# Performance work log

Hardware: AMD Instinct MI355X
Metric: run time of the kernel (lower is better)

## Reference

```python
"""Hybrid autoregressive decoder trunk: DEPTH post-norm (DeepNorm) layers.
Each layer, with alpha = (2*DEPTH)^(1/4):
  x <- LN1(alpha*x + 0.5*SwiGLU_1(x))                         (macaron half-step FFN)
  p  = x @ W_in   (one combined projection, columns partitioned among head groups)
  x <- LN2(alpha*x + concat[RWKV7(p_A), MultiScalePool(p_B), NSA(p_C)] @ W_out)
  x <- LN3(alpha*x + 0.5*SwiGLU_2(x))                         (macaron half-step FFN)
All token mixers are causal. Input x: (BATCH, SEQ, D_MODEL) float32.
Output: (BATCH, SEQ, D_MODEL).
"""
import numpy as np
import jax
import jax.numpy as jnp
from jax import lax

D_MODEL = 2048
BATCH = 4
SEQ = 4096
DEPTH = 4

F32 = jnp.float32
HEAD_DIM = 64
D_MIX = D_MODEL
D_RWKV = (3 * D_MIX) // 8
D_POOL = D_MIX // 4
D_NSA = D_MIX - D_RWKV - D_POOL
RW_HEADS = D_RWKV // HEAD_DIM
RW_DECAY_LORA = 64
RW_A_LORA = 64
RW_GATE_LORA = 128
RW_GN_EPS = 64e-5
RW_COLS = 3 * D_RWKV + RW_DECAY_LORA + RW_A_LORA + RW_GATE_LORA
RW_SPLITS = (D_RWKV, 2 * D_RWKV, 3 * D_RWKV, 3 * D_RWKV + RW_DECAY_LORA,
             3 * D_RWKV + RW_DECAY_LORA + RW_A_LORA)
POOL_WINDOWS = (2, 4, 8, 16)
POOL_GROUP = D_POOL // 4
NSA_HEADS = D_NSA // HEAD_DIM
NSA_KV_HEADS = 3
NSA_GQA = NSA_HEADS // NSA_KV_HEADS
NSA_KV = NSA_KV_HEADS * HEAD_DIM
NSA_COLS = D_NSA + 6 * NSA_KV + 3 * NSA_HEADS
NSA_SPLITS = (D_NSA, D_NSA + NSA_KV, D_NSA + 2 * NSA_KV, D_NSA + 3 * NSA_KV,
              D_NSA + 4 * NSA_KV, D_NSA + 5 * NSA_KV, D_NSA + 6 * NSA_KV)
CMP_BLOCK = 32
CMP_STRIDE = 16
CMP_HIDDEN = 256
SEL_BLOCK = 64
SEL_TOPK = 16
FORCE_SCORE = 1e9
WINDOW = 512
Q_BLOCK = 128
SEL_Q_CHUNK = 64
ROPE_THETA = 500000.0
ROPE_DIM = HEAD_DIM // 4
D_FF = ((8 * D_MODEL // 3 + 127) // 128) * 128
IN_COLS = RW_COLS + D_POOL + NSA_COLS
ALPHA = (2 * DEPTH) ** 0.25
BETA = (8 * DEPTH) ** -0.25
LN_EPS = 1e-5


def layer_norm(x, g, b):
    xf = x.astype(F32)
    mu = xf.mean(-1, keepdims=True)
    var = jnp.square(xf - mu).mean(-1, keepdims=True)
    return ((xf - mu) * lax.rsqrt(var + LN_EPS) * g + b).astype(x.dtype)


def swiglu(x, w_up, w_down):
    a, b = jnp.split(x @ w_up, 2, axis=-1)
    return (jax.nn.silu(a) * b) @ w_down


def token_shift(t):
    return jnp.pad(t[:, :-1], ((0, 0), (1, 0), (0, 0)))


def partial_rope(x, pos):
    half = ROPE_DIM // 2
    inv_freq = ROPE_THETA ** (-jnp.arange(half, dtype=F32) / half)
    ang = pos.astype(F32)[:, None] * inv_freq
    cos, sin = jnp.cos(ang)[:, None, :], jnp.sin(ang)[:, None, :]
    x1, x2, xp = x[..., :half], x[..., half:ROPE_DIM], x[..., ROPE_DIM:]
    rot = jnp.concatenate([x1 * cos - x2 * sin, x2 * cos + x1 * sin], axis=-1)
    return jnp.concatenate([rot.astype(x.dtype), xp], axis=-1)


def masked_softmax(s, mask):
    s = jnp.where(mask, s.astype(F32), -jnp.inf)
    m = jnp.max(s, axis=-1, keepdims=True)
    m = jnp.where(jnp.isfinite(m), m, 0.0)
    e = jnp.where(mask, jnp.exp(s - m), 0.0)
    return e / jnp.maximum(e.sum(-1, keepdims=True), jnp.finfo(F32).tiny)


def rwkv7_mix(p, mu, w0, w2, a0, a2, g2, k_k, k_a, r_k, gn_g, gn_b):
    """RWKV-7 time mixing. p: (B, S, RW_COLS) -> (B, S, D_RWKV)."""
    B, S, _ = p.shape
    dt = p.dtype
    p = p + (token_shift(p) - p) * mu
    r, k, v, wl, al, gl = jnp.split(p, RW_SPLITS, axis=-1)
    w = -jax.nn.softplus(-(w0 + jnp.tanh(wl) @ w2).astype(F32)) - 0.5
    decay = jnp.exp(-jnp.exp(w))
    a = jax.nn.sigmoid((a0 + al @ a2).astype(F32))
    g = jax.nn.sigmoid(gl) @ g2

    def heads(t):
        return t.astype(F32).reshape(B, S, RW_HEADS, HEAD_DIM)

    kk = heads(k * k_k)
    kk = kk / jnp.maximum(jnp.linalg.norm(kk, axis=-1, keepdims=True), 1e-12)
    k_mod = k.astype(F32) * (1.0 + (a - 1.0) * k_a)
    r_h, k_h, v_h, w_h, a_h = heads(r), heads(k_mod), heads(v), heads(decay), heads(a)

    def step(state, inp):
        r_t, w_t, k_t, v_t, kk_t, a_t = inp
        sa = jnp.einsum('bhvk,bhk->bhv', state, kk_t)
        state = (state * w_t[:, :, None, :]
                 - sa[..., None] * (kk_t * a_t)[:, :, None, :]
                 + v_t[..., :, None] * k_t[..., None, :])
        return state, jnp.einsum('bhvk,bhk->bhv', state, r_t)

    xs = tuple(jnp.moveaxis(t, 1, 0) for t in (r_h, w_h, k_h, v_h, kk, a_h))
    state0 = jnp.zeros((B, RW_HEADS, HEAD_DIM, HEAD_DIM), F32)
    _, y = lax.scan(step, state0, xs)
    y = jnp.moveaxis(y, 0, 1)
    ym = y.mean(-1, keepdims=True)
    yv = jnp.square(y - ym).mean(-1, keepdims=True)
    y = ((y - ym) * lax.rsqrt(yv + RW_GN_EPS)).reshape(B, S, D_RWKV) * gn_g + gn_b
    bonus = (jnp.sum(r_h * k_h * r_k, axis=-1, keepdims=True) * v_h).reshape(B, S, D_RWKV)
    return ((y + bonus) * g).astype(dt)


def pool_mix(p, pool_w, pool_b, pool_scale):
    """Causal multi-scale pooling. p: (B, S, D_POOL) -> (B, S, D_POOL)."""
    B, S, _ = p.shape
    n_g = len(POOL_WINDOWS)
    pf = p.astype(F32).reshape(B, S, n_g, POOL_GROUP)
    cs = jnp.cumsum(pf, axis=1)
    t1 = jnp.arange(1, S + 1, dtype=F32)
    pooled = []
    for gi, win in enumerate(POOL_WINDOWS):
        c = cs[:, :, gi]
        lagged = jnp.pad(c, ((0, 0), (win, 0), (0, 0)))[:, :S]
        count = jnp.minimum(t1, float(win))[None, :, None]
        pooled.append((c - lagged) / count - pf[:, :, gi])
    z = jnp.stack(pooled, axis=2)
    z = jnp.einsum('bsgc,gcd->bsgd', z, pool_w) + pool_b.reshape(n_g, POOL_GROUP)
    z = z * pool_scale.reshape(n_g, POOL_GROUP)
    return z.reshape(B, S, D_POOL).astype(p.dtype)


def compress(blocks, pe, w1, w2):
    h = jnp.einsum('bnlhd,ldf->bnhf', blocks + pe[:, None, :], w1)
    return jax.nn.gelu(h) @ w2


def nsa_mix(p, pos, cmp_pe_k, cmp_pe_v, cmp_k_w1, cmp_k_w2, cmp_v_w1, cmp_v_w2, gate_b):
    """Native sparse attention. p: (B, S, NSA_COLS) -> (B, S, D_NSA)."""
    B, S, _ = p.shape
    dt = p.dtype
    q, kc, vc, ks, vs, kw, vw, gl = jnp.split(p, NSA_SPLITS, axis=-1)
    kv_shape = (B, S, NSA_KV_HEADS, HEAD_DIM)
    q = partial_rope(q.reshape(B, S, NSA_HEADS, HEAD_DIM), pos)
    q = q.reshape(B, S, NSA_KV_HEADS, NSA_GQA, HEAD_DIM) * (HEAD_DIM ** -0.5)
    kc, vc, vs, vw = (t.reshape(kv_shape) for t in (kc, vc, vs, vw))
    ks = partial_rope(ks.reshape(kv_shape), pos)
    kw = partial_rope(kw.reshape(kv_shape), pos)
    gates = jax.nn.sigmoid((gl + gate_b).astype(F32)).reshape(B, S, NSA_KV_HEADS, NSA_GQA, 3)

    n_cmp = (S - CMP_BLOCK) // CMP_STRIDE + 1
    cmp_start = np.arange(n_cmp) * CMP_STRIDE
    cmp_idx = cmp_start[:, None] + np.arange(CMP_BLOCK)[None, :]
    cmp_end = cmp_start + CMP_BLOCK - 1
    k_cmp = compress(kc[:, cmp_idx], cmp_pe_k, cmp_k_w1, cmp_k_w2)
    v_cmp = compress(vc[:, cmp_idx], cmp_pe_v, cmp_v_w1, cmp_v_w2)
    k_cmp = partial_rope(k_cmp, jnp.asarray(cmp_end))
    s_cmp = jnp.einsum('bshgd,bnhd->bshgn', q, k_cmp)
    mask_cmp = (jnp.asarray(cmp_end)[None, :] <= pos[:, None])[None, :, None, None, :]
    p_cmp = masked_softmax(s_cmp, mask_cmp)
    o_cmp = jnp.einsum('bshgn,bnhd->bshgd', p_cmp.astype(dt), v_cmp)

    n_sel = S // SEL_BLOCK
    k_sel = min(SEL_TOPK, n_sel)
    sel_start = np.arange(n_sel) * SEL_BLOCK
    overlap = np.clip(np.minimum(cmp_start[:, None] + CMP_BLOCK, sel_start[None, :] + SEL_BLOCK)
                      - np.maximum(cmp_start[:, None], sel_start[None, :]), 0, None) / CMP_BLOCK
    imp = jnp.einsum('bshgn,nj->bshj', p_cmp, jnp.asarray(overlap, F32))
    blk = jnp.arange(n_sel)[None, :]
    cur = (pos // SEL_BLOCK)[:, None]
    forced = (blk == 0) | (blk == cur) | (blk == cur - 1)
    score = jnp.where(forced[None, :, None, :], FORCE_SCORE, imp)
    score = jnp.where((blk <= cur)[None, :, None, :], score, -jnp.inf)
    top_val, top_idx = lax.top_k(score, k_sel)
    top_ok = top_val > -jnp.inf
    ks_blk = ks.reshape(B, n_sel, SEL_BLOCK, NSA_KV_HEADS, HEAD_DIM).transpose(0, 3, 1, 2, 4)
    vs_blk = vs.reshape(B, n_sel, SEL_BLOCK, NSA_KV_HEADS, HEAD_DIM).transpose(0, 3, 1, 2, 4)
    nc = S // SEL_Q_CHUNK
    b_ix = jnp.arange(B)[:, None, None, None]
    h_ix = jnp.arange(NSA_KV_HEADS)[None, None, :, None]
    tok = jnp.arange(SEL_BLOCK)

    def chunk_first(t):
        return jnp.moveaxis(t.reshape(B, nc, SEL_Q_CHUNK, *t.shape[2:]), 1, 0)

    def sel_chunk(args):
        qc, idx, ok, qpos = args
        kg = ks_blk[b_ix, h_ix, idx]
        vg = vs_blk[b_ix, h_ix, idx]
        kpos = idx[..., None] * SEL_BLOCK + tok
        mask = ok[..., None] & (kpos <= qpos[None, :, None, None, None])
        s = jnp.einsum('bchgd,bchkld->bchgkl', qc, kg)
        pr = masked_softmax(s.reshape(*s.shape[:4], -1), mask.reshape(*mask.shape[:3], 1, -1))
        return jnp.einsum('bchgn,bchnd->bchgd', pr.astype(dt),
                          vg.reshape(*vg.shape[:3], -1, HEAD_DIM))

    o_sel = lax.map(sel_chunk, (chunk_first(q), chunk_first(top_idx), chunk_first(top_ok),
                                pos.reshape(nc, SEL_Q_CHUNK)))
    o_sel = jnp.moveaxis(o_sel, 0, 1).reshape(B, S, NSA_KV_HEADS, NSA_GQA, HEAD_DIM)

    n_qb = S // Q_BLOCK
    span = WINDOW + Q_BLOCK
    win_idx = np.arange(n_qb)[:, None] * Q_BLOCK + np.arange(span)[None, :]
    pad = ((0, 0), (WINDOW, 0), (0, 0), (0, 0))
    kb = jnp.pad(kw, pad)[:, win_idx]
    vb = jnp.pad(vw, pad)[:, win_idx]
    kpos = (win_idx - WINDOW)[:, None, :]
    qpos = np.arange(S).reshape(n_qb, Q_BLOCK)[:, :, None]
    mask_w = (kpos >= 0) & (kpos <= qpos) & (kpos > qpos - WINDOW)
    qb = q.reshape(B, n_qb, Q_BLOCK, NSA_KV_HEADS, NSA_GQA, HEAD_DIM)
    s_w = jnp.einsum('bnqhgd,bnkhd->bnhgqk', qb, kb)
    p_w = masked_softmax(s_w, jnp.asarray(mask_w)[None, :, None, None])
    o_win = jnp.einsum('bnhgqk,bnkhd->bnqhgd', p_w.astype(dt), vb)
    o_win = o_win.reshape(B, S, NSA_KV_HEADS, NSA_GQA, HEAD_DIM)

    o = gates[..., 0:1] * o_cmp + gates[..., 1:2] * o_sel + gates[..., 2:3] * o_win
    return o.reshape(B, S, D_NSA).astype(dt)


def setup_inputs(seed: int = 0) -> dict:
    key = jax.random.key(seed)
    keys = iter(jax.random.split(key, 48))
    L = DEPTH

    def nrm(shape, scale):
        return scale * jax.random.normal(next(keys), shape, F32)

    def unif(shape, lo, hi):
        return jax.random.uniform(next(keys), shape, F32, lo, hi)

    return {
        "x": nrm((BATCH, SEQ, D_MODEL), 1.0),
        "ffn1_w_up": nrm((L, D_MODEL, 2 * D_FF), D_MODEL ** -0.5),
        "ffn1_w_down": nrm((L, D_FF, D_MODEL), BETA * D_FF ** -0.5),
        "ln1_g": 1.0 + nrm((L, D_MODEL), 0.02),
        "ln1_b": nrm((L, D_MODEL), 0.02),
        "w_in": nrm((L, D_MODEL, IN_COLS), D_MODEL ** -0.5),
        "rw_mu": unif((L, RW_COLS), 0.0, 1.0),
        "rw_w0": unif((L, D_RWKV), -6.0, -1.0),
        "rw_w2": nrm((L, RW_DECAY_LORA, D_RWKV), RW_DECAY_LORA ** -0.5),
        "rw_a0": nrm((L, D_RWKV), 0.1),
        "rw_a2": nrm((L, RW_A_LORA, D_RWKV), RW_A_LORA ** -0.5),
        "rw_g2": nrm((L, RW_GATE_LORA, D_RWKV), RW_GATE_LORA ** -0.5),
        "rw_k_k": 0.85 + nrm((L, D_RWKV), 0.02),
        "rw_k_a": 1.0 + nrm((L, D_RWKV), 0.02),
        "rw_r_k": nrm((L, RW_HEADS, HEAD_DIM), 0.1),
        "rw_gn_g": 1.0 + nrm((L, D_RWKV), 0.02),
        "rw_gn_b": nrm((L, D_RWKV), 0.02),
        "pool_w": nrm((L, len(POOL_WINDOWS), POOL_GROUP, POOL_GROUP), POOL_GROUP ** -0.5),
        "pool_b": nrm((L, D_POOL), 0.02),
        "pool_scale": 1.0 + nrm((L, D_POOL), 0.1),
        "nsa_cmp_pe_k": nrm((L, CMP_BLOCK, HEAD_DIM), 0.02),
        "nsa_cmp_pe_v": nrm((L, CMP_BLOCK, HEAD_DIM), 0.02),
        "nsa_cmp_k_w1": nrm((L, CMP_BLOCK, HEAD_DIM, CMP_HIDDEN), (CMP_BLOCK * HEAD_DIM) ** -0.5),
        "nsa_cmp_k_w2": nrm((L, CMP_HIDDEN, HEAD_DIM), CMP_HIDDEN ** -0.5),
        "nsa_cmp_v_w1": nrm((L, CMP_BLOCK, HEAD_DIM, CMP_HIDDEN), (CMP_BLOCK * HEAD_DIM) ** -0.5),
        "nsa_cmp_v_w2": nrm((L, CMP_HIDDEN, HEAD_DIM), CMP_HIDDEN ** -0.5),
        "nsa_gate_b": nrm((L, 3 * NSA_HEADS), 0.1),
        "w_out": nrm((L, D_MIX, D_MODEL), BETA * D_MIX ** -0.5),
        "ln2_g": 1.0 + nrm((L, D_MODEL), 0.02),
        "ln2_b": nrm((L, D_MODEL), 0.02),
        "ffn2_w_up": nrm((L, D_MODEL, 2 * D_FF), D_MODEL ** -0.5),
        "ffn2_w_down": nrm((L, D_FF, D_MODEL), BETA * D_FF ** -0.5),
        "ln3_g": 1.0 + nrm((L, D_MODEL), 0.02),
        "ln3_b": nrm((L, D_MODEL), 0.02),
    }


def reference(x, ffn1_w_up, ffn1_w_down, ln1_g, ln1_b, w_in, rw_mu, rw_w0, rw_w2, rw_a0,
              rw_a2, rw_g2, rw_k_k, rw_k_a, rw_r_k, rw_gn_g, rw_gn_b, pool_w, pool_b,
              pool_scale, nsa_cmp_pe_k, nsa_cmp_pe_v, nsa_cmp_k_w1, nsa_cmp_k_w2,
              nsa_cmp_v_w1, nsa_cmp_v_w2, nsa_gate_b, w_out, ln2_g, ln2_b, ffn2_w_up,
              ffn2_w_down, ln3_g, ln3_b):
    pos = jnp.arange(x.shape[1])
    for l in range(DEPTH):
        x = layer_norm(ALPHA * x + 0.5 * swiglu(x, ffn1_w_up[l], ffn1_w_down[l]), ln1_g[l], ln1_b[l])
        p = x @ w_in[l]
        p_rw, p_pool, p_nsa = jnp.split(p, (RW_COLS, RW_COLS + D_POOL), axis=-1)
        y_rw = rwkv7_mix(p_rw, rw_mu[l], rw_w0[l], rw_w2[l], rw_a0[l], rw_a2[l], rw_g2[l],
                         rw_k_k[l], rw_k_a[l], rw_r_k[l], rw_gn_g[l], rw_gn_b[l])
        y_pool = pool_mix(p_pool, pool_w[l], pool_b[l], pool_scale[l])
        y_nsa = nsa_mix(p_nsa, pos, nsa_cmp_pe_k[l], nsa_cmp_pe_v[l], nsa_cmp_k_w1[l],
                        nsa_cmp_k_w2[l], nsa_cmp_v_w1[l], nsa_cmp_v_w2[l], nsa_gate_b[l])
        y = jnp.concatenate([y_rw, y_pool, y_nsa], axis=-1) @ w_out[l]
        x = layer_norm(ALPHA * x + y, ln2_g[l], ln2_b[l])
        x = layer_norm(ALPHA * x + 0.5 * swiglu(x, ffn2_w_up[l], ffn2_w_down[l]), ln3_g[l], ln3_b[l])
    return x
```

## Files before the change

### kernel.hip

```cpp
#include <hip/hip_runtime.h>
#include <cstdio>
#include <cstdint>
namespace pg8 {
#define PG8_LAS __attribute__((address_space(3)))
typedef unsigned short bf16_t;
typedef short bf16x8 __attribute__((ext_vector_type(8)));
typedef float f32x4 __attribute__((ext_vector_type(4)));
typedef unsigned u32x4 __attribute__((ext_vector_type(4)));
constexpr int BM = 256, BK = 64, HALF = 128, HTB = HALF * BK * 2  , STAGE_BYTES = 8 * HTB, NXCD = 8, WGM = 8;

__host__ __device__ __forceinline__ int lds_byte(int r, int c) { const int st = (r >> 4) * 2 + (c >> 5), rr = r & 15, cc = c & 31, ob = rr * 64 + cc * 2; return st * 1024 + (ob ^ (((ob >> 9) & 1) << 5)); }
__host__ __device__ __forceinline__ void stage_rc(int b, int& R, int& C) { const int st = b / 1024, sb = b % 1024, swz = sb ^ (((sb >> 9) & 1) << 5); R = (st >> 1) * 16 + swz / 64; C = (st & 1) * 32 + (swz % 64) / 2; }
__host__ __device__ __forceinline__ int perm32(int rho) { const int n = rho >> 4, i = rho & 15; return 8 * (i >> 2) + 4 * n + (i & 3); }

struct Unit { int pm, pn; };
struct Gemm { const bf16_t* A; const bf16_t* Bt; int M, N, K; };

struct StaticOrder {
    int nM, nN, nwg, G, c;
    __host__ __device__ void init(int M, int N, int G_, int c_) { nM = M / BM; nN = N / BM; nwg = nM * nN; G = G_; c = c_; }
    __host__ __device__ bool next(int i, Unit& u) const {
        const long L = (long)i * G + c; if (L >= nwg) return false;
        int wgid = (int)L; { const int q = nwg / NXCD, r = nwg % NXCD, xcd = wgid % NXCD, off = wgid / NXCD; wgid = (xcd < r ? xcd * (q + 1) : r * (q + 1) + (xcd - r) * q) + off; }
        const int nig = WGM * nN, gid = wgid / nig, fm = gid * WGM, gsz = (nM - fm) < WGM ? (nM - fm) : WGM;
        u.pm = fm + ((wgid % nig) % gsz); u.pn = (wgid % nig) / gsz; return true;
    }
    __device__ __forceinline__ void a_ready(const Unit&) const {}
    __device__ __forceinline__ void done(const Unit&) const {}
};

__device__ __forceinline__ unsigned cvt_pk_bf16(float lo, float hi) { unsigned r; asm volatile("v_cvt_pk_bf16_f32 %0, %1, %2" : "=v"(r) : "v"(lo), "v"(hi)); return r; }
typedef float f32x2 __attribute__((ext_vector_type(2)));
struct EpiSwiGLU {
    static constexpr bool PERM = true, AFTER_DRAIN = false;
    bf16_t* H; int ldh;
    __device__ __forceinline__ void operator()(const f32x4 (&acc)[2][2][4][2], const Unit& u, int wr, int wc, int fr, int fq) const {
        const int row0 = u.pm * BM + wr * 64 + fr, col0 = u.pn * HALF + wc * 32 + 8 * fq;
#pragma unroll
        for (int ai = 0; ai < 2; ++ai)
#pragma unroll
            for (int m = 0; m < 4; ++m) { bf16_t* rowp = H + (size_t)(row0 + ai * HALF + m * 16) * ldh + col0;
                float hv[8];
#pragma unroll
                for (int n = 0; n < 2; ++n)
#pragma unroll
                    for (int i = 0; i < 4; ++i) { const float a = acc[ai][0][m][n][i], b = acc[ai][1][m][n][i];
                        const float e = __builtin_amdgcn_exp2f(a * -1.44269504089f); hv[n * 4 + i] = a * __builtin_amdgcn_rcpf(1.0f + e) * b; }
                u32x4 w; w.x = cvt_pk_bf16(hv[0], hv[1]); w.y = cvt_pk_bf16(hv[2], hv[3]); w.z = cvt_pk_bf16(hv[4], hv[5]); w.w = cvt_pk_bf16(hv[6], hv[7]);
                *(u32x4*)rowp = w; }
    }
};
struct EpiResid {
    static constexpr bool PERM = false, AFTER_DRAIN = false;
    const float* X; float* Y; int ldc; float alpha, s;
    __device__ __forceinline__ void operator()(const f32x4 (&acc)[2][2][4][2], const Unit& u, int wr, int wc, int fr, int fq) const {
        const int row0 = u.pm * BM + wr * 64 + fr, col0 = u.pn * BM + wc * 32 + 4 * fq;
#pragma unroll
        for (int ai = 0; ai < 2; ++ai)
#pragma unroll
            for (int m = 0; m < 4; ++m) { const size_t off = (size_t)(row0 + ai * HALF + m * 16) * ldc + col0;
#pragma unroll
                for (int bj = 0; bj < 2; ++bj)
#pragma unroll
                    for (int n = 0; n < 2; ++n) { const f32x4 xv = *(const f32x4*)(X + off + bj * HALF + n * 16); *(f32x4*)(Y + off + bj * HALF + n * 16) = xv * alpha + acc[ai][bj][m][n] * s; }
                asm volatile("" ::: "memory"); }
    }
};
struct EpiF32 {
    static constexpr bool PERM = false, AFTER_DRAIN = false;
    float* C; int ldc;
    __device__ __forceinline__ void operator()(const f32x4 (&acc)[2][2][4][2], const Unit& u, int wr, int wc, int fr, int fq) const {
        const int row0 = u.pm * BM + wr * 64 + fr, col0 = u.pn * BM + wc * 32 + 4 * fq;
#pragma unroll
        for (int ai = 0; ai < 2; ++ai)
#pragma unroll
            for (int m = 0; m < 4; ++m) { float* rowp = C + (size_t)(row0 + ai * HALF + m * 16) * ldc + col0;
#pragma unroll
                for (int bj = 0; bj < 2; ++bj)
#pragma unroll
                    for (int n = 0; n < 2; ++n) *(f32x4*)(rowp + bj * HALF + n * 16) = acc[ai][bj][m][n]; }
    }
};

template <class Epi, class Sched, bool ALIGN_EPI = false, bool SP2 = false>
__device__ __forceinline__ void gemm_phase(PG8_LAS unsigned char* lds, const Gemm g, const Sched& S, const Epi& E) {
    int tid_ = threadIdx.x; asm volatile("" : "+v"(tid_));
    const int tid = tid_, wid = __builtin_amdgcn_readfirstlane(tid >> 6), lane = tid & 63, wr = wid >> 2, wc = wid & 3, fr = lane & 15, fq = lane >> 4;
    const int K = g.K, nt = K / BK;
    unsigned voffA[2], voffB[2];
#pragma unroll
    for (int i = 0; i < 2; ++i) { int R, C; stage_rc(tid * 16 + i * 8192, R, C); const int Rb = Epi::PERM ? ((R & ~31) + perm32(R & 31)) : R;
        voffA[i] = (unsigned)(R * K + C) * 2u; voffB[i] = (unsigned)(Rb * K + C) * 2u; }
    const size_t kstep = (size_t)(BK * 2);
    const size_t hstep = (size_t)HALF * K * 2;
    const size_t tstep = 2 * hstep;
    const unsigned ldsw = (unsigned)wid * 1024u;
    const int aoff = lds_byte(wr * 64 + fr, fq * 8), boff = lds_byte(wc * 32 + fr, fq * 8);
#define PG8_SA(b, h) (((b) * 2 + (h)) * HTB)
#define PG8_SB(b, h) ((4 + (b) * 2 + (h)) * HTB)
#define PG8_STAGE(bufoff, gbase, voff) do { _Pragma("unroll") for (int _i = 0; _i < 2; ++_i) \
        __builtin_amdgcn_global_load_lds((const unsigned*)((const char*)(gbase) + (voff)[_i]), (PG8_LAS unsigned*)(lds + (bufoff) + ldsw + _i * 8192), 16, 0, 0); } while (0)
#define PG8_LDA(dst, b, h) do { _Pragma("unroll") for (int m = 0; m < 4; ++m) _Pragma("unroll") for (int k = 0; k < 2; ++k) dst[m][k] = *(const PG8_LAS bf16x8*)(lds + PG8_SA(b, h) + aoff + m * 2048 + k * 1024); } while (0)
#define PG8_LDB(dst, b, h) do { _Pragma("unroll") for (int n = 0; n < 2; ++n) _Pragma("unroll") for (int k = 0; k < 2; ++k) dst[n][k] = *(const PG8_LAS bf16x8*)(lds + PG8_SB(b, h) + boff + n * 2048 + k * 1024); } while (0)
#define PG8_MMA(ai, bj, At, Bt) do { __builtin_amdgcn_s_setprio(1); _Pragma("unroll") for (int m = 0; m < 4; ++m) _Pragma("unroll") for (int n = 0; n < 2; ++n) _Pragma("unroll") for (int k = 0; k < 2; ++k) \
        acc[ai][bj][m][n] = __builtin_amdgcn_mfma_f32_16x16x32_bf16(Bt[n][k], At[m][k], acc[ai][bj][m][n], 0, 0, 0); __builtin_amdgcn_s_setprio(0); } while (0)
#define PG8_WAIT_V(n) asm volatile("s_waitcnt vmcnt(" #n ")" ::: "memory")
#define PG8_WAIT_L(n) asm volatile("s_waitcnt lgkmcnt(" #n ")" ::: "memory")
#define PG8_BAR __builtin_amdgcn_s_barrier()
#define PG8_SCHED __builtin_amdgcn_sched_barrier(0)
    Unit cur, nxt; int ui = 0;
    if (!S.next(0, cur)) return;
    f32x4 acc[2][2][4][2];
#pragma unroll
    for (int a = 0; a < 2; ++a)
#pragma unroll
        for (int b = 0; b < 2; ++b)
#pragma unroll
            for (int m = 0; m < 4; ++m)
#pragma unroll
                for (int n = 0; n < 2; ++n) acc[a][b][m][n] = (f32x4){0.f, 0.f, 0.f, 0.f};
    bf16x8 At[4][2], B0[2][2], B1[2][2];
    const char* cA = (const char*)g.A + (size_t)cur.pm * tstep; const char* cB = (const char*)g.Bt + (size_t)cur.pn * tstep;
    S.a_ready(cur);
    if constexpr (SP2) {
        PG8_STAGE(PG8_SB(0, 0), cB, voffB); PG8_STAGE(PG8_SB(0, 1), cB + hstep, voffB); PG8_STAGE(PG8_SA(0, 0), cA, voffA); PG8_STAGE(PG8_SA(0, 1), cA + hstep, voffA);
        if (wr == 1) PG8_BAR;
        PG8_WAIT_V(2); PG8_BAR;
        PG8_STAGE(PG8_SB(1, 0), cB + kstep, voffB); PG8_STAGE(PG8_SA(1, 0), cA + kstep, voffA); PG8_STAGE(PG8_SB(1, 1), cB + hstep + kstep, voffB);
        PG8_WAIT_V(6); PG8_BAR;
    } else {
        PG8_STAGE(PG8_SB(0, 0), cB, voffB); PG8_STAGE(PG8_SA(0, 0), cA, voffA); PG8_STAGE(PG8_SB(0, 1), cB + hstep, voffB); PG8_STAGE(PG8_SA(0, 1), cA + hstep, voffA);
        if (wr == 1) PG8_BAR;
        PG8_WAIT_V(4); PG8_BAR;
        PG8_STAGE(PG8_SB(1, 0), cB + kstep, voffB); PG8_STAGE(PG8_SA(1, 0), cA + kstep, voffA); PG8_STAGE(PG8_SB(1, 1), cB + hstep + kstep, voffB);
        PG8_WAIT_V(6); PG8_BAR;
    }
    for (;;) {
        const bool has_next = S.next(ui + 1, nxt);
        const char* nA = has_next ? (const char*)g.A + (size_t)nxt.pm * tstep : cA; const char* nB = has_next ? (const char*)g.Bt + (size_t)nxt.pn * tstep : cB;
        for (int t = 0; t < nt; t += 2) {
            const bool last = (t == nt - 2);
            const char* a1 = cA + (size_t)(t + 1) * kstep;
            const char* a2 = last ? nA : cA + (size_t)(t + 2) * kstep; const char* b2 = last ? nB : cB + (size_t)(t + 2) * kstep;
            const char* a3 = a2 + kstep; const char* b3 = b2 + kstep;
            if (last && has_next) S.a_ready(nxt);
            if constexpr (SP2) {
            PG8_LDB(B0, 0, 0); PG8_LDB(B1, 0, 1); PG8_SCHED; PG8_LDA(At, 0, 0); PG8_STAGE(PG8_SA(1, 1), a1 + hstep, voffA);
            PG8_WAIT_V(8); PG8_WAIT_L(0); PG8_BAR; PG8_MMA(0, 0, At, B0); PG8_MMA(0, 1, At, B1); PG8_BAR; PG8_SCHED;
            PG8_LDA(At, 0, 1); PG8_STAGE(PG8_SB(0, 0), b2, voffB); PG8_STAGE(PG8_SB(0, 1), b2 + hstep, voffB); PG8_STAGE(PG8_SA(0, 0), a2, voffA);
            PG8_WAIT_V(8); PG8_WAIT_L(0); PG8_BAR; PG8_MMA(1, 0, At, B0); PG8_MMA(1, 1, At, B1); PG8_BAR; PG8_SCHED;
            PG8_LDB(B0, 1, 0); PG8_LDB(B1, 1, 1); PG8_SCHED; PG8_LDA(At, 1, 0); PG8_STAGE(PG8_SA(0, 1), a2 + hstep, voffA);
            PG8_WAIT_V(8); PG8_WAIT_L(0); PG8_BAR; PG8_MMA(0, 0, At, B0); PG8_MMA(0, 1, At, B1); PG8_BAR; PG8_SCHED;
            PG8_LDA(At, 1, 1); PG8_STAGE(PG8_SB(1, 0), b3, voffB); PG8_STAGE(PG8_SB(1, 1), b3 + hstep, voffB); PG8_STAGE(PG8_SA(1, 0), a3, voffA);
            PG8_WAIT_V(8); PG8_WAIT_L(0); PG8_BAR; PG8_MMA(1, 0, At, B0); PG8_MMA(1, 1, At, B1); PG8_BAR; PG8_SCHED;
            } else {
            PG8_LDB(B0, 0, 0); PG8_SCHED; PG8_LDA(At, 0, 0); PG8_STAGE(PG8_SA(1, 1), a1 + hstep, voffA);
            PG8_WAIT_L(8); PG8_BAR; PG8_WAIT_L(0); PG8_MMA(0, 0, At, B0); PG8_BAR; PG8_SCHED;
            PG8_LDB(B1, 0, 1); PG8_STAGE(PG8_SB(0, 0), b2, voffB);
            PG8_BAR; PG8_WAIT_L(0); PG8_MMA(0, 1, At, B1); PG8_BAR;
            PG8_LDA(At, 0, 1); PG8_STAGE(PG8_SA(0, 0), a2, voffA);
            PG8_BAR; PG8_WAIT_L(0); PG8_MMA(1, 0, At, B0); PG8_BAR; PG8_SCHED;
            PG8_STAGE(PG8_SB(0, 1), b2 + hstep, voffB);
            PG8_WAIT_V(6); PG8_BAR; PG8_MMA(1, 1, At, B1); PG8_BAR;
            PG8_LDB(B0, 1, 0); PG8_SCHED; PG8_LDA(At, 1, 0); PG8_STAGE(PG8_SA(0, 1), a2 + hstep, voffA);
            PG8_WAIT_L(8); PG8_BAR; PG8_WAIT_L(0); PG8_MMA(0, 0, At, B0); PG8_BAR; PG8_SCHED;
            PG8_LDB(B1, 1, 1); PG8_STAGE(PG8_SB(1, 0), b3, voffB);
            PG8_BAR; PG8_WAIT_L(0); PG8_MMA(0, 1, At, B1); PG8_BAR;
            PG8_LDA(At, 1, 1); PG8_STAGE(PG8_SA(1, 0), a3, voffA);
            PG8_BAR; PG8_WAIT_L(0); PG8_MMA(1, 0, At, B0); PG8_BAR; PG8_SCHED;
            PG8_STAGE(PG8_SB(1, 1), b3 + hstep, voffB);
            PG8_WAIT_V(6); PG8_BAR; PG8_MMA(1, 1, At, B1); PG8_BAR;
            }
        }
        if constexpr (ALIGN_EPI) { if (wr == 0) PG8_BAR; }
        if constexpr (!Epi::AFTER_DRAIN) { E(acc, cur, wr, wc, fr, fq); S.done(cur); }
        if (!has_next) break;
#pragma unroll
        for (int a = 0; a < 2; ++a)
#pragma unroll
            for (int b = 0; b < 2; ++b)
#pragma unroll
                for (int m = 0; m < 4; ++m)
#pragma unroll
                    for (int n = 0; n < 2; ++n) acc[a][b][m][n] = (f32x4){0.f, 0.f, 0.f, 0.f};
        cur = nxt; cA = nA; cB = nB; ++ui;
        if constexpr (ALIGN_EPI) { if (wr == 1) PG8_BAR; }
    }
    PG8_WAIT_V(0);
    if constexpr (!ALIGN_EPI) { if (wr == 0) PG8_BAR; }
    PG8_BAR;
    if constexpr (Epi::AFTER_DRAIN) { E.fused(acc, cur, wr, wc, fr, fq, lds, wid, lane); S.done(cur); }
#undef PG8_SA
#undef PG8_SB
#undef PG8_STAGE
#undef PG8_LDA
#undef PG8_LDB
#undef PG8_MMA
#undef PG8_WAIT_V
#undef PG8_WAIT_L
#undef PG8_BAR
#undef PG8_SCHED
}
}

constexpr int NWAVES = 8, NTHR = 512;
constexpr int NB = 4, SEQ = 4096, DM = 2048, MTOK = NB * SEQ, NLAYER = 4;
constexpr int DFF = 5504, NUP = 2 * DFF;
constexpr int INC = 5028, INP = 5120;
constexpr int DRW = 768, RWC = 2560, PO_POOL = 2560, DPOOL = 512, PO_NSA = 3072;
constexpr int PO_Q = PO_NSA, PO_KC = PO_NSA + 768, PO_VC = PO_KC + 192, PO_KS = PO_VC + 192, PO_VS = PO_KS + 192, PO_KW = PO_VS + 192, PO_VW = PO_KW + 192, PO_GL = PO_VW + 192;
static_assert(PO_GL + 36 == INC, "W_in column map");
constexpr int NCMP = 255, NCMPP = 256;
constexpr float ALPHA = 1.6817928305074290f;
constexpr float LN_EPS = 1e-5f, GN_EPS = 64e-5f;
constexpr int NPH = 1 + 13 * NLAYER;

constexpr size_t MiB = 1u << 20;
constexpr size_t WS_CTL = 0, CTL_ZERO_BYTES = 1 * MiB;
constexpr size_t WS_ROPE = 1 * MiB;
constexpr size_t WS_KC = 2 * MiB, WS_VC = 2 * MiB + 512 * 1024;
constexpr size_t WS_SC = 3 * MiB;
constexpr size_t WS_WUP1 = 8 * MiB, WS_WDN1 = 51 * MiB, WS_WIN = WS_WDN1 + 21 * MiB + 512 * 1024, WS_WOUT = WS_WIN + 20 * MiB, WS_WUP2 = WS_WOUT + 8 * MiB, WS_WDN2 = WS_WUP2 + 43 * MiB;
constexpr size_t WS_XB = 165 * MiB;
static_assert(WS_WDN2 + (size_t)DM * DFF * 2 <= WS_XB, "weights map");
constexpr size_t WS_CAT = 229 * MiB;
constexpr size_t WS_QR = 293 * MiB;
constexpr size_t WS_KS = 317 * MiB, WS_KW = 323 * MiB, WS_VS = 329 * MiB, WS_VW = 335 * MiB;
constexpr size_t WS_P = 341 * MiB;
constexpr size_t WS_H = 661 * MiB;
constexpr size_t WS_Y = 833 * MiB;
constexpr size_t WS_SV = WS_H;
constexpr size_t SV_STRIDE = 48 * MiB;
static_assert(WS_SV + 6 * SV_STRIDE <= WS_Y + 128 * MiB, "scan overlay");
constexpr size_t WS_G = 961 * MiB, WS_YS = 1009 * MiB;
constexpr size_t WS_VST = 1057 * MiB, WS_VWT = 1063 * MiB;
constexpr size_t WS_VCT = 6 * MiB;
constexpr size_t WS_SW = 1069 * MiB;
constexpr size_t WS_W2T = WS_SW, WS_A2T = WS_W2T + 768 * 64 * 2, WS_G2T = WS_A2T + 768 * 64 * 2, WS_PWT = WS_G2T + 768 * 128 * 2;
constexpr size_t WS_W1T = WS_PWT + 4 * 128 * 128 * 2, WS_W2CT = WS_W1T + 2 * 256 * 2048 * 2, WS_CBIAS = WS_W2CT + 2 * 64 * 256 * 2;
constexpr size_t WS_END = 1073 * MiB;
static_assert(WS_CBIAS + 2 * 256 * 4 <= WS_END, "small weights map");

constexpr int LDS_SCRATCH = 147456;
constexpr int LDS_BYTES = LDS_SCRATCH + 1024, MISC_OFF = LDS_SCRATCH + 320;

#define GAS __attribute__((address_space(1)))
#define LAS __attribute__((address_space(3)))
typedef unsigned short bf16;
typedef float f32x4 __attribute__((ext_vector_type(4)));
typedef float f32x2 __attribute__((ext_vector_type(2)));
typedef unsigned u32x4 __attribute__((ext_vector_type(4)));
typedef unsigned u32x2 __attribute__((ext_vector_type(2)));
#define LDS_WAIT() asm volatile("s_waitcnt lgkmcnt(0)" ::: "memory")
__device__ __forceinline__ unsigned f2bf(float f) { unsigned u = __builtin_bit_cast(unsigned, f); return (u + 0x7fffu + ((u >> 16) & 1u)) >> 16; }
__device__ __forceinline__ unsigned pk2(float lo, float hi) { return f2bf(lo) | (f2bf(hi) << 16); }
__device__ __forceinline__ float bf2f(unsigned short b) { return __builtin_bit_cast(float, ((unsigned)b) << 16); }
__device__ __forceinline__ float wave_sum(float v) {
#pragma unroll
    for (int o = 1; o < 64; o <<= 1) v += __shfl_xor(v, o);
    return v;
}
__device__ __forceinline__ float wave_max(float v) {
#pragma unroll
    for (int o = 1; o < 64; o <<= 1) v = fmaxf(v, __shfl_xor(v, o));
    return v;
}
__device__ __forceinline__ float sigmoidf_(float x) { return 1.0f / (1.0f + expf(-x)); }
template <int CTRL> __device__ __forceinline__ float dpp_f(float v) { return __builtin_bit_cast(float, __builtin_amdgcn_update_dpp(0, __builtin_bit_cast(int, v), CTRL, 0xF, 0xF, true)); }
__device__ __forceinline__ float row16_sum(float v) {
    v += dpp_f<0xB1>(v); v += dpp_f<0x4E>(v); v += dpp_f<0x141>(v); v += dpp_f<0x140>(v); return v;
}

#define XB_TMO      128
#define XB_XCNT(j)  (256  + 64 * (j))
#define XB_XSUB(j)  (1280 + 64 * (j))
#define XB_XGEN(j)  (2304 + 64 * (j))
#define XB_TOP      3328
#define XB_TOPGEN   3392
#define XCD_BAR_WORDS 3456
#define XB_SPIN_CAP (1u << 18)

__device__ __forceinline__ unsigned xb_ld(unsigned* p)              { return __hip_atomic_load(p, __ATOMIC_RELAXED, __HIP_MEMORY_SCOPE_AGENT); }
__device__ __forceinline__ unsigned xb_add(unsigned* p, unsigned v) { return __hip_atomic_fetch_add(p, v, __ATOMIC_RELAXED, __HIP_MEMORY_SCOPE_AGENT); }
__device__ __forceinline__ unsigned xb_xcc_id() { return (unsigned)__builtin_amdgcn_s_getreg((3 << 11) | 20) & 0xFu; }
#define XB_SPIN(cond, bar) do { unsigned _sp = 0; while (cond) { __builtin_amdgcn_s_sleep(1); \
    if ((++_sp & 255u) == 0u) { if (xb_ld(&(bar)[XB_TMO])) break; if (_sp > XB_SPIN_CAP) { atomicAdd(&(bar)[XB_TMO], 1u); break; } } } } while (0)

struct XcdBarrier {
    unsigned* bar; unsigned x;
    volatile LAS unsigned* st;
};

__device__ __forceinline__ XcdBarrier xcd_barrier_post(unsigned* bar, volatile LAS unsigned* st) {
    XcdBarrier b; b.bar = bar; b.x = xb_xcc_id(); b.st = st;
    if (threadIdx.x == 0) (void)xb_add(&bar[XB_XCNT(b.x)], 1u);
    return b;
}
__device__ __forceinline__ void xcd_barrier_complete(unsigned* bar, unsigned x, unsigned& nloc, unsigned& nx) {
    const unsigned G = gridDim.x * gridDim.y * gridDim.z;
    unsigned sum, cnt, mine, sp = 0u;
    for (;;) {
        sum = 0u; cnt = 0u; mine = 0u;
#pragma unroll
        for (unsigned j = 0; j < 16; ++j) { const unsigned c = xb_ld(&bar[XB_XCNT(j)]); sum += c; cnt += (c > 0u) ? 1u : 0u; mine = (j == x) ? c : mine; }
        if (sum == G) break;
        __builtin_amdgcn_s_sleep(1);
        if ((++sp & 255u) == 0u) { if (xb_ld(&bar[XB_TMO])) break; if (sp > XB_SPIN_CAP) { atomicAdd(&bar[XB_TMO], 1u); break; } }
    }
    nloc = mine > 0u ? mine : 1u; nx = cnt > 0u ? cnt : 1u;
}

__device__ __forceinline__ void xcd_barrier(const XcdBarrier& b) {
    asm volatile("s_waitcnt vmcnt(0)" ::: "memory");
    __syncthreads();
    if (threadIdx.x == 0) {
        unsigned* bar = b.bar;
        __builtin_amdgcn_s_waitcnt(0);
        unsigned nloc = b.st[0], nx = b.st[1];
        if (nloc == 0u) { xcd_barrier_complete(bar, b.x, nloc, nx); b.st[0] = nloc; b.st[1] = nx; }
        const unsigned old = xb_add(&bar[XB_XSUB(b.x)], 1u);
        const unsigned gen = old / nloc;
        if (old + 1u == (gen + 1u) * nloc) {
            __builtin_amdgcn_fence(__ATOMIC_RELEASE, "agent");
            asm volatile("s_waitcnt vmcnt(0)" ::: "memory");
            const unsigned og = xb_add(&bar[XB_TOP], 1u);
            const unsigned tg = og / nx;
            if (og + 1u == (tg + 1u) * nx) xb_add(&bar[XB_TOPGEN], 1u);
            else XB_SPIN(xb_ld(&bar[XB_TOPGEN]) == tg, bar);
            __builtin_amdgcn_fence(__ATOMIC_ACQUIRE, "agent");
            xb_add(&bar[XB_XGEN(b.x)], 1u);
            asm volatile("s_waitcnt vmcnt(0)" ::: "memory");
        } else {
            XB_SPIN(xb_ld(&bar[XB_XGEN(b.x)]) == gen, bar);
            __builtin_amdgcn_fence(__ATOMIC_ACQUIRE, "agent");
            asm volatile("s_waitcnt vmcnt(0)" ::: "memory");
        }
    }
    __syncthreads();
}

struct Args { const float* in[34]; float* out; unsigned char* ws; int ph_lo, ph_hi; };
__device__ __forceinline__ int opaque0() { int z = 0; asm volatile("" : "+s"(z)); return z; }
#define OPQ_S(x) asm volatile("" : "+s"(x))
#define OPQ_SI(x) do { (x) = __builtin_amdgcn_readfirstlane(x); asm volatile("" : "+s"(x)); } while (0)
#define OPQ_V(x) asm volatile("" : "+v"(x))
#define INPTR(a, idx) ((a).in[(idx) + opaque0()])
enum { I_X = 0, I_UP1, I_DN1, I_LN1G, I_LN1B, I_WIN, I_MU, I_W0, I_W2, I_A0, I_A2, I_G2, I_KK, I_KA, I_RK, I_GNG, I_GNB, I_PW, I_PB, I_PS, I_PEK, I_PEV, I_CK1, I_CK2, I_CV1, I_CV2, I_GB, I_WOUT, I_LN2G, I_LN2B, I_UP2, I_DN2, I_LN3G, I_LN3B };

__device__ __forceinline__ void transpose_item(const float* W, int K, int Nsrc, bf16* WT, int dst0, LAS float* scr, int k0, int n0, int lane) {
    const int n = n0 + (lane & 31); const bool ok = n < Nsrc;
#pragma unroll 8
    for (int i = 0; i < 32; ++i) { const int kk = 2 * i + (lane >> 5); scr[kk * 33 + (lane & 31)] = ok ? W[(size_t)(k0 + kk) * Nsrc + n] : 0.f; }
    LDS_WAIT();
    const int c = lane & 7;
#pragma unroll
    for (int j = 0; j < 4; ++j) { const int nn = (lane >> 3) + 8 * j; const LAS float* s = scr + (8 * c) * 33 + nn;
        u32x4 o; o.x = pk2(s[0 * 33], s[1 * 33]); o.y = pk2(s[2 * 33], s[3 * 33]); o.z = pk2(s[4 * 33], s[5 * 33]); o.w = pk2(s[6 * 33], s[7 * 33]);
        *(u32x4*)(WT + (size_t)(dst0 + nn) * K + k0 + 8 * c) = o; }
    LDS_WAIT();
}
__device__ __forceinline__ int up_dst_row(int n0) { return n0 < DFF ? 256 * (n0 / 128) + (n0 % 128) : 256 * ((n0 - DFF) / 128) + 128 + ((n0 - DFF) % 128); }

__device__ __forceinline__ void phase_wconv(const Args& a, int l, LAS unsigned char* lds, int gw, int NGW, int wave, int lane) {
    OPQ_SI(gw); OPQ_SI(wave); OPQ_V(lane);
    LAS float* scr = (LAS float*)(lds + wave * 16384);
    unsigned char* ws = a.ws + opaque0();
    constexpr int I_UP = (DM / 64) * (NUP / 32), I_DN = (DFF / 64) * (DM / 32), I_IN = (DM / 64) * (INP / 32), I_OUT = (DM / 64) * (DM / 32);
    constexpr int NIT = 2 * I_UP + 2 * I_DN + I_IN + I_OUT + 24 + 24 + 48 + 32 + 512 + 16;
    for (int it = gw; it < NIT; it += NGW) {
        int r = it;
        if (r < 2 * I_UP) { const int which = r / I_UP; r -= which * I_UP; const int nblk = NUP / 32, kb = r / nblk, nb = r % nblk;
            const float* W = a.in[which ? I_UP2 : I_UP1] + (size_t)l * DM * NUP; bf16* WT = (bf16*)(ws + (which ? WS_WUP2 : WS_WUP1));
            transpose_item(W, DM, NUP, WT, up_dst_row(32 * nb), scr, 64 * kb, 32 * nb, lane); continue; }
        r -= 2 * I_UP;
        if (r < 2 * I_DN) { const int which = r / I_DN; r -= which * I_DN; const int nblk = DM / 32, kb = r / nblk, nb = r % nblk;
            const float* W = a.in[which ? I_DN2 : I_DN1] + (size_t)l * DFF * DM; bf16* WT = (bf16*)(ws + (which ? WS_WDN2 : WS_WDN1));
            transpose_item(W, DFF, DM, WT, 32 * nb, scr, 64 * kb, 32 * nb, lane); continue; }
        r -= 2 * I_DN;
        if (r < I_IN) { const int nblk = INP / 32, kb = r / nblk, nb = r % nblk;
            transpose_item(INPTR(a, I_WIN) + (size_t)l * DM * INC, DM, INC, (bf16*)(ws + WS_WIN), 32 * nb, scr, 64 * kb, 32 * nb, lane); continue; }
        r -= I_IN;
        if (r < I_OUT) { const int nblk = DM / 32, kb = r / nblk, nb = r % nblk;
            transpose_item(INPTR(a, I_WOUT) + (size_t)l * DM * DM, DM, DM, (bf16*)(ws + WS_WOUT), 32 * nb, scr, 64 * kb, 32 * nb, lane); continue; }
        r -= I_OUT;
        if (r < 24) { transpose_item(INPTR(a, I_W2) + (size_t)l * 64 * DRW, 64, DRW, (bf16*)(ws + WS_W2T), 32 * r, scr, 0, 32 * r, lane); continue; } r -= 24;
        if (r < 24) { transpose_item(INPTR(a, I_A2) + (size_t)l * 64 * DRW, 64, DRW, (bf16*)(ws + WS_A2T), 32 * r, scr, 0, 32 * r, lane); continue; } r -= 24;
        if (r < 48) { const int kb = r / 24, nb = r % 24; transpose_item(INPTR(a, I_G2) + (size_t)l * 128 * DRW, 128, DRW, (bf16*)(ws + WS_G2T), 32 * nb, scr, 64 * kb, 32 * nb, lane); continue; } r -= 48;
        if (r < 32) { const int gi = r >> 3, q = r & 7, kb = q >> 2, nb = q & 3; transpose_item(INPTR(a, I_PW) + ((size_t)l * 4 + gi) * 128 * 128, 128, 128, (bf16*)(ws + WS_PWT) + gi * 128 * 128, 32 * nb, scr, 64 * kb, 32 * nb, lane); continue; } r -= 32;
        if (r < 512) { const int ten = r >> 8, q = r & 255, kb = q >> 3, nb = q & 7; transpose_item(INPTR(a, ten ? I_CV1 : I_CK1) + (size_t)l * 2048 * 256, 2048, 256, (bf16*)(ws + WS_W1T) + (size_t)ten * 256 * 2048, 32 * nb, scr, 64 * kb, 32 * nb, lane); continue; } r -= 512;
        { const int ten = r >> 3, q = r & 7, kb = q >> 1, nb = q & 1; transpose_item(INPTR(a, ten ? I_CV2 : I_CK2) + (size_t)l * 256 * 64, 256, 64, (bf16*)(ws + WS_W2CT) + (size_t)ten * 64 * 256, 32 * nb, scr, 64 * kb, 32 * nb, lane); }
    }
    if (gw / NWAVES == NGW / NWAVES - 1) { const int tid2 = wave * 64 + lane, ten = tid2 >> 8, f = tid2 & 255;
        const float* pe = INPTR(a, ten ? I_PEV : I_PEK) + (size_t)l * 2048; const float* w1 = INPTR(a, ten ? I_CV1 : I_CK1) + (size_t)l * 2048 * 256 + f; float acc = 0.f;
        for (int k = 0; k < 2048; ++k) acc = fmaf(pe[k], w1[(size_t)k * 256], acc);
        ((float*)(ws + WS_CBIAS))[ten * 256 + f] = acc; }
}

__device__ __forceinline__ void phase_prologue(const Args& a, int gtid, int NGT) {
    OPQ_V(gtid);
    const f32x4* x4 = (const f32x4*)INPTR(a, I_X); u32x2* xb = (u32x2*)(a.ws + WS_XB);
    for (size_t i = gtid; i < (size_t)MTOK * DM / 4; i += NGT) { const f32x4 v = x4[i]; u32x2 o; o.x = pk2(v.x, v.y); o.y = pk2(v.z, v.w); xb[i] = o; }
    f32x2* rope = (f32x2*)(a.ws + WS_ROPE);
    for (int i = gtid; i < SEQ * 8; i += NGT) { const int s = i >> 3, k = i & 7;
        const float inv = powf(500000.0f, -(float)k * 0.125f); const float ang = (float)s * inv;
        const double ad = (double)ang; const double q = __builtin_rint(ad * 0.15915494309189535); const double rr = ad - q * 6.283185307179586;
        const float rf = (float)rr; rope[i] = (f32x2){cosf(rf), sinf(rf)}; }
}

__device__ __forceinline__ void phase_ln(const float* Y, const float* g, const float* b, float* X, bf16* XB, int gw, int NGW, int lane) {
    OPQ_SI(gw); OPQ_V(lane);
    f32x4 gv[8], bv[8];
#pragma unroll
    for (int j = 0; j < 8; ++j) { gv[j] = ((const f32x4*)g)[64 * j + lane]; bv[j] = ((const f32x4*)b)[64 * j + lane]; }
    for (int m = gw; m < MTOK; m += NGW) {
        const f32x4* yr = (const f32x4*)(Y + (size_t)m * DM) + lane; f32x4 v[8]; float s = 0.f;
#pragma unroll
        for (int j = 0; j < 8; ++j) { v[j] = yr[64 * j]; s += (v[j].x + v[j].y) + (v[j].z + v[j].w); }
        const float mean = wave_sum(s) * (1.f / DM); float s2 = 0.f;
#pragma unroll
        for (int j = 0; j < 8; ++j) { v[j] = v[j] - mean; s2 += (v[j].x * v[j].x + v[j].y * v[j].y) + (v[j].z * v[j].z + v[j].w * v[j].w); }
        const float rstd = 1.f / sqrtf(wave_sum(s2) * (1.f / DM) + LN_EPS);
        f32x4* xr = (f32x4*)(X + (size_t)m * DM) + lane; u32x2* xb = (u32x2*)(XB + (size_t)m * DM) + lane;
#pragma unroll
        for (int j = 0; j < 8; ++j) { const f32x4 o = v[j] * rstd * gv[j] + bv[j]; xr[64 * j] = o; u32x2 w; w.x = pk2(o.x, o.y); w.y = pk2(o.z, o.w); xb[64 * j] = w; }
    }
}


typedef float f32x16 __attribute__((ext_vector_type(16)));
typedef short bf16x8 __attribute__((ext_vector_type(8)));
#define MFMA32(a, b, c) __builtin_amdgcn_mfma_f32_32x32x16_bf16((a), (b), (c), 0, 0, 0)
#define WSYNC() asm volatile("s_waitcnt lgkmcnt(0)" ::: "memory")
__device__ __forceinline__ void half_swap(float x, float& lo, float& hi) { float a = x, b = x; asm volatile("s_nop 1\n\tv_permlane32_swap_b32 %0, %1" : "+v"(a), "+v"(b)); lo = a; hi = b; }
__device__ __forceinline__ float half_max(float x) { float lo, hi; half_swap(x, lo, hi); return fmaxf(lo, hi); }
__device__ __forceinline__ float half_sum(float x) { float lo, hi; half_swap(x, lo, hi); return lo + hi; }
__device__ __forceinline__ float other_half(float x, int h) { float lo, hi; half_swap(x, lo, hi); return h ? lo : hi; }
__device__ __forceinline__ unsigned cvtpk(float lo, float hi) { unsigned r; asm volatile("v_cvt_pk_bf16_f32 %0, %1, %2" : "=v"(r) : "v"(lo), "v"(hi)); return r; }
__device__ __forceinline__ float half32_sum(float v) { v = row16_sum(v); float a = v, b = v; asm volatile("s_nop 1\n\tv_permlane16_swap_b32 %0, %1" : "+v"(a), "+v"(b)); return a + b; }
__device__ __forceinline__ int vt_pos(int k) { return 16 * ((k >> 2) & 1) + 8 * (k >> 4) + 4 * ((k >> 3) & 1) + (k & 3); }

#ifndef M1_PREFETCH
#define M1_PREFETCH 1
#endif
constexpr int XP = 264, ZP = 520, HP = 264;
__device__ __forceinline__ bf16x8 lds_frag(const LAS bf16* p) { return *(const LAS bf16x8*)p; }
__device__ __forceinline__ bf16x8 cvt8(const f32x4 a, const f32x4 b) { u32x4 w; w.x = cvtpk(a.x, a.y); w.y = cvtpk(a.z, a.w); w.z = cvtpk(b.x, b.y); w.w = cvtpk(b.z, b.w); return __builtin_bit_cast(bf16x8, w); }
__device__ __forceinline__ void phase_m1(const Args& a, int l, LAS unsigned char* lds, int bid, int G, int tid, int wave, int lane) {
    OPQ_SI(bid); OPQ_V(tid); OPQ_SI(wave); lane = tid & 63;
    unsigned char* ws = a.ws + opaque0(); const float* P = (const float*)(ws + WS_P);
    const int r = lane & 31, h = lane >> 5;
    const f32x2* rope = (const f32x2*)(ws + WS_ROPE);
    for (int unit = bid; unit < MTOK / 64; unit += G) {
        const int t0 = unit * 64, b = t0 >> 12, s0 = t0 & (SEQ - 1);
        LAS bf16* XL = (LAS bf16*)lds;
        LAS bf16* ZL = (LAS bf16*)(lds + 64 * XP * 2);
        { const float* mu = INPTR(a, I_MU) + (size_t)l * RWC;
            for (int i = tid; i < 64 * 256; i += NTHR) { const int tt = i >> 8, j = i & 255, col = 2304 + j; const int m = t0 + tt;
                const float pc = P[(size_t)m * INP + col]; const float pp = (s0 + tt) > 0 ? P[(size_t)(m - 1) * INP + col] : 0.f; const float v = pc + (pp - pc) * mu[col];
                const float f = j < 64 ? tanhf(v) : (j < 128 ? v : sigmoidf_(v)); XL[tt * XP + j] = (bf16)f2bf(f); }
            {
                const int ch = tid, gi = ch >> 7, win = 2 << gi; const float* pp = P + (size_t)t0 * INP + PO_POOL + ch; float sum = 0.f;
                for (int j = 1; j < win; ++j) if (s0 - j >= 0) sum += pp[-(ptrdiff_t)j * INP];
#pragma unroll 8
                for (int tt = 0; tt < 64; ++tt) { const int s = s0 + tt; const float cur = pp[(size_t)tt * INP]; sum += cur; const int cnt = (s + 1) < win ? (s + 1) : win;
                    ZL[tt * ZP + ch] = (bf16)f2bf(sum / (float)cnt - cur); if (s - win + 1 >= 0) sum -= pp[((ptrdiff_t)tt - win + 1) * INP]; } } }
        __syncthreads();
        {
            const float* mu = INPTR(a, I_MU) + (size_t)l * RWC; const float* w0 = INPTR(a, I_W0) + (size_t)l * DRW; const float* a0 = INPTR(a, I_A0) + (size_t)l * DRW;
            const float* k_k = INPTR(a, I_KK) + (size_t)l * DRW; const float* k_a = INPTR(a, I_KA) + (size_t)l * DRW; const float* r_k = INPTR(a, I_RK) + (size_t)l * DRW;
            const bf16* W2T = (const bf16*)(ws + WS_W2T); const bf16* A2T = (const bf16*)(ws + WS_A2T); const bf16* G2T = (const bf16*)(ws + WS_G2T);
            float* vKK = (float*)(ws + WS_SV); float* vWR = (float*)(ws + WS_SV + SV_STRIDE); float* vW = (float*)(ws + WS_SV + 2 * SV_STRIDE);
            float* vKM = (float*)(ws + WS_SV + 3 * SV_STRIDE); float* vBB = (float*)(ws + WS_SV + 4 * SV_STRIDE); float* vV = (float*)(ws + WS_SV + 5 * SV_STRIDE);
            float* vG = (float*)(ws + WS_G); float* SC = (float*)(ws + WS_SC);
#pragma unroll 1
            for (int jj = 0; jj < 3; ++jj) {
                const int job = wave + 8 * jj, hd = job >> 1, th = job & 1;
                f32x16 aU[2], aA[2];
#pragma unroll
                for (int t = 0; t < 2; ++t)
#pragma unroll
                    for (int i = 0; i < 16; ++i) { aU[t][i] = 0.f; aA[t][i] = 0.f; }
                const LAS bf16* xa = XL + (32 * th + r) * XP + 8 * h;
#pragma unroll
                for (int ks = 0; ks < 4; ++ks) { const bf16x8 xt = lds_frag(xa + 16 * ks), xl = lds_frag(xa + 64 + 16 * ks);
#pragma unroll
                    for (int t = 0; t < 2; ++t) { const int c = hd * 64 + 32 * t + r;
                        aU[t] = MFMA32(xt, *(const bf16x8*)(W2T + (size_t)c * 64 + 16 * ks + 8 * h), aU[t]);
                        aA[t] = MFMA32(xl, *(const bf16x8*)(A2T + (size_t)c * 64 + 16 * ks + 8 * h), aA[t]); } }
                float pmr[2], pmk[2], pmv[2], pw0[2], pa0[2], pkk[2], pka[2], prk[2];
#pragma unroll
                for (int t = 0; t < 2; ++t) { const int c = hd * 64 + 32 * t + r; pmr[t] = mu[c]; pmk[t] = mu[768 + c]; pmv[t] = mu[1536 + c]; pw0[t] = w0[c]; pa0[t] = a0[c]; pkk[t] = k_k[c]; pka[t] = k_a[c]; prk[t] = r_k[c]; }
                const int lo_p = 4 * h * INP + hd * 64 + r, lo_s = 4 * h * DRW + hd * 64 + r;
                float ld[2][12];
#define M1_LOADROW(buf, i) do { int mr_ = t0 + 32 * th + ((i) & 3) + 8 * ((i) >> 2); OPQ_SI(mr_); const bool first_ = (s0 + 32 * th + ((i) & 3) + 8 * ((i) >> 2) + 4 * h) == 0; \
        const float* pc_ = P + (size_t)mr_ * INP; const float* pp_ = pc_ - INP; _Pragma("unroll") for (int t = 0; t < 2; ++t) { const int o = lo_p + 32 * t; \
        buf[6 * t + 0] = pc_[o]; buf[6 * t + 1] = pc_[o + 768]; buf[6 * t + 2] = pc_[o + 1536]; buf[6 * t + 3] = first_ ? 0.f : pp_[o]; buf[6 * t + 4] = first_ ? 0.f : pp_[o + 768]; buf[6 * t + 5] = first_ ? 0.f : pp_[o + 1536]; } } while (0)
                M1_LOADROW(ld[0], 0);
#pragma unroll
                for (int i = 0; i < 16; ++i) {
#if M1_PREFETCH
                    if (i + 1 < 16) M1_LOADROW(ld[(i + 1) & 1], i + 1);
#else
                    if (i > 0) M1_LOADROW(ld[i & 1], i);
#endif
                    int mrow = t0 + 32 * th + (i & 3) + 8 * (i >> 2); OPQ_SI(mrow);
                    float rr[2], kv[2], vv[2], dec[2], av[2], kr[2], km[2];
                    float ss = 0.f, s1 = 0.f, s2 = 0.f, s3 = 0.f;
#pragma unroll
                    for (int t = 0; t < 2; ++t) { const float* L = ld[i & 1] + 6 * t;
                        const float rc = L[0], kc = L[1], vc = L[2], rp = L[3], kp = L[4], vp = L[5];
                        rr[t] = rc + (rp - rc) * pmr[t]; kv[t] = kc + (kp - kc) * pmk[t]; vv[t] = vc + (vp - vc) * pmv[t];
                        const float uu = pw0[t] + aU[t][i]; const float z = -uu; const float sp = z > 20.f ? z : log1pf(expf(z)); dec[t] = expf(-expf(-sp - 0.5f));
                        av[t] = sigmoidf_(pa0[t] + aA[t][i]);
                        kr[t] = kv[t] * pkk[t]; km[t] = kv[t] * (1.0f + (av[t] - 1.0f) * pka[t]);
                        ss += kr[t] * kr[t]; s1 += kr[t] * av[t] * rr[t]; s2 += km[t] * rr[t]; s3 += rr[t] * km[t] * prk[t]; }
                    ss = half32_sum(ss); s1 = half32_sum(s1); s2 = half32_sum(s2); s3 = half32_sum(s3);
                    const float invn = 1.0f / fmaxf(sqrtf(ss), 1e-12f);
                    const size_t ro = (size_t)mrow * DRW;
#pragma unroll
                    for (int t = 0; t < 2; ++t) { const int o = lo_s + 32 * t; const float kk = kr[t] * invn;
                        (vKK + ro)[o] = kk; (vWR + ro)[o] = dec[t] * rr[t]; (vW + ro)[o] = dec[t]; (vKM + ro)[o] = km[t]; (vBB + ro)[o] = kk * av[t]; (vV + ro)[o] = vv[t]; }
                    if (r == 0) *(f32x4*)(SC + ((size_t)mrow * 12 + hd) * 4 + 4 * h * 48) = (f32x4){s1 * invn, s2, s3, 0.f};
                    asm volatile("" ::: "memory");
                }
#undef M1_LOADROW
                { f32x16 aG[2];
#pragma unroll
                    for (int t = 0; t < 2; ++t)
#pragma unroll
                        for (int i = 0; i < 16; ++i) aG[t][i] = 0.f;
#pragma unroll
                    for (int ks = 0; ks < 8; ++ks) { const bf16x8 xg = lds_frag(xa + 128 + 16 * ks);
#pragma unroll
                        for (int t = 0; t < 2; ++t) { const int c = hd * 64 + 32 * t + r; aG[t] = MFMA32(xg, *(const bf16x8*)(G2T + (size_t)c * 128 + 16 * ks + 8 * h), aG[t]); } }
#pragma unroll
                    for (int i = 0; i < 16; ++i) { int mrow = t0 + 32 * th + (i & 3) + 8 * (i >> 2); OPQ_SI(mrow); float* gp = vG + (size_t)mrow * DRW;
#pragma unroll
                        for (int t = 0; t < 2; ++t) gp[lo_s + 32 * t] = aG[t][i]; } }
            }
        }
        {
            int lane_b = lane; OPQ_V(lane_b); const int r = lane_b & 31, h = lane_b >> 5;
            const int gi = wave >> 1, th = wave & 1; const bf16* PWT = (const bf16*)(ws + WS_PWT) + gi * 128 * 128;
            const float* pb = INPTR(a, I_PB) + (size_t)l * DPOOL + gi * 128; const float* psc = INPTR(a, I_PS) + (size_t)l * DPOOL + gi * 128; bf16* CAT = (bf16*)(ws + WS_CAT);
            f32x16 acc[4];
#pragma unroll
            for (int t = 0; t < 4; ++t)
#pragma unroll
                for (int i = 0; i < 16; ++i) acc[t][i] = 0.f;
            const LAS bf16* za = ZL + (32 * th + r) * ZP + gi * 128 + 8 * h;
#pragma unroll
            for (int ks = 0; ks < 8; ++ks) { const bf16x8 zf = lds_frag(za + 16 * ks);
#pragma unroll
                for (int t = 0; t < 4; ++t) acc[t] = MFMA32(zf, *(const bf16x8*)(PWT + (size_t)(32 * t + r) * 128 + 16 * ks + 8 * h), acc[t]); }
#pragma unroll
            for (int t = 0; t < 4; ++t) { const int d = 32 * t + r; const float bv = pb[d], sv = psc[d];
#pragma unroll
                for (int i = 0; i < 16; ++i) { const int m = t0 + 32 * th + (i & 3) + 8 * (i >> 2) + 4 * h; CAT[(size_t)m * DM + DRW + gi * 128 + d] = (bf16)f2bf((acc[t][i] + bv) * sv); } }
        }
        __syncthreads();
        {
            int tid_c = tid; OPQ_V(tid_c); const int tid = tid_c;
            bf16* QR = (bf16*)(ws + WS_QR); bf16* KS = (bf16*)(ws + WS_KS); bf16* KW = (bf16*)(ws + WS_KW); bf16* VST = (bf16*)(ws + WS_VST); bf16* VWT = (bf16*)(ws + WS_VWT);
            LAS float* T0 = (LAS float*)lds; LAS float* T1 = T0 + 64 * 193;
            for (int i = tid; i < 64 * 1152; i += NTHR) { const int tt = i / 1152, c = i - tt * 1152; const int m = t0 + tt, s = s0 + tt; const float* pr = P + (size_t)m * INP;
                int src; bf16* dst; float scale = 1.f;
                if (c < 768) { src = PO_Q + c; dst = QR + (size_t)m * 768 + c; scale = 0.125f * 1.4426950408889634f; }
                else if (c < 960) { const int cc = c - 768; src = PO_KS + cc; dst = KS + (((size_t)(b * 3 + (cc >> 6)) * 128 + (s >> 5)) * 32 + (s & 31)) * 64 + (cc & 63); }
                else { const int cc = c - 960; src = PO_KW + cc; dst = KW + (((size_t)(b * 3 + (cc >> 6)) * 128 + (s >> 5)) * 32 + (s & 31)) * 64 + (cc & 63); }
                const int d = c & 63; float v = pr[src];
                if (d < 16) { const f32x2 cs = rope[s * 8 + (d & 7)]; v = d < 8 ? v * cs.x - pr[src + 8] * cs.y : v * cs.x + pr[src - 8] * cs.y; }
                *dst = (bf16)f2bf(v * scale); }
            for (int i = tid; i < 64 * 384; i += NTHR) { const int tt = i / 384, c = i - tt * 384; const float* pr = P + (size_t)(t0 + tt) * INP;
                if (c < 192) T0[tt * 193 + c] = pr[PO_VS + c]; else T1[tt * 193 + (c - 192)] = pr[PO_VW + (c - 192)]; }
            __syncthreads();
            for (int i = tid; i < 384 * 64; i += NTHR) { const int c2 = i >> 6, tok = i & 63; const int which = c2 >= 192, c = which ? c2 - 192 : c2;
                const float v = (which ? T1 : T0)[tok * 193 + c]; const int sk = s0 + tok;
                bf16* dst = (which ? VWT : VST) + (((size_t)(b * 3 + (c >> 6)) * 128 + (sk >> 5)) * 64 + (c & 63)) * 32 + vt_pos(sk & 31); *dst = (bf16)f2bf(v); }
        }
        __syncthreads();
    }
    {
        int lane_d = lane; OPQ_V(lane_d); const int r = lane_d & 31, h = lane_d >> 5;
        LAS bf16* HL = (LAS bf16*)lds;
        const float* cbias = (const float*)(ws + WS_CBIAS); bf16* KC = (bf16*)(ws + WS_KC); bf16* VCT = (bf16*)(ws + WS_VCT);
        for (int u = bid; u < 2 * NB * 3 * 8; u += G) {
            const int ten = u / 96, q = u - ten * 96, b = q / 24, q2 = q - b * 24, hh = q2 >> 3, nt = q2 & 7, n0 = 32 * nt;
            const bf16* W1T = (const bf16*)(ws + WS_W1T) + (size_t)ten * 256 * 2048 + (size_t)(32 * wave + r) * 2048 + 8 * h;
            const int tk0 = 16 * (n0 + r);
            const float* pa = P + ((size_t)b * SEQ + tk0) * INP + (ten ? PO_VC : PO_KC) + hh * 64 + 8 * h;
            f32x16 acc;
#pragma unroll
            for (int i = 0; i < 16; ++i) acc[i] = 0.f;
            f32x4 xa[2][8]; bf16x8 wb[2][4];
#define CMP_LOAD(sl, ll) do { const bool ok_ = tk0 + (ll) < SEQ; const float* pl_ = pa + (size_t)(ll) * INP; _Pragma("unroll") for (int ds = 0; ds < 4; ++ds) { \
        xa[sl][2 * ds] = ok_ ? *(const f32x4*)(pl_ + 16 * ds) : (f32x4){0.f, 0.f, 0.f, 0.f}; xa[sl][2 * ds + 1] = ok_ ? *(const f32x4*)(pl_ + 16 * ds + 4) : (f32x4){0.f, 0.f, 0.f, 0.f}; \
        wb[sl][ds] = *(const bf16x8*)(W1T + 64 * (ll) + 16 * ds); } } while (0)
            CMP_LOAD(0, 0);
#pragma unroll 1
            for (int ll = 0; ll < 32; ll += 2) {
                CMP_LOAD(1, ll + 1);
#pragma unroll
                for (int ds = 0; ds < 4; ++ds) acc = MFMA32(cvt8(xa[0][2 * ds], xa[0][2 * ds + 1]), wb[0][ds], acc);
                if (ll + 2 < 32) CMP_LOAD(0, ll + 2);
#pragma unroll
                for (int ds = 0; ds < 4; ++ds) acc = MFMA32(cvt8(xa[1][2 * ds], xa[1][2 * ds + 1]), wb[1][ds], acc);
            }
#undef CMP_LOAD
            { const float cb = cbias[ten * 256 + 32 * wave + r];
#pragma unroll
                for (int i = 0; i < 16; ++i) { const float x = acc[i] + cb; const float gl = 0.5f * x * (1.0f + tanhf(0.7978845608028654f * (x + 0.044715f * x * x * x)));
                    HL[((i & 3) + 8 * (i >> 2) + 4 * h) * HP + 32 * wave + r] = (bf16)f2bf(gl); } }
            __syncthreads();
            if (wave < 2) {
                const bf16* W2CT = (const bf16*)(ws + WS_W2CT) + (size_t)ten * 64 * 256 + (size_t)(32 * wave + r) * 256 + 8 * h;
                f32x16 o;
#pragma unroll
                for (int i = 0; i < 16; ++i) o[i] = 0.f;
                const LAS bf16* ha = HL + r * HP + 8 * h;
#pragma unroll
                for (int ks = 0; ks < 16; ++ks) o = MFMA32(lds_frag(ha + 16 * ks), *(const bf16x8*)(W2CT + 16 * ks), o);
                const int d = 32 * wave + r;
#pragma unroll
                for (int i = 0; i < 16; ++i) { const int n = n0 + (i & 3) + 8 * (i >> 2) + 4 * h; float v = o[i];
                    if (ten == 0) { const float other = dpp_f<0x128>(v);
                        if (wave == 0 && r < 16) { const f32x2 cs = rope[((16 * n + 31) & (SEQ - 1)) * 8 + (r & 7)]; v = r < 8 ? v * cs.x - other * cs.y : v * cs.x + other * cs.y; }
                        if (n < NCMP) KC[((size_t)(b * 3 + hh) * NCMPP + n) * 64 + d] = (bf16)f2bf(v); }
                    else if (n < NCMP) VCT[(((size_t)(b * 3 + hh) * 8 + (n >> 5)) * 64 + d) * 32 + vt_pos(n & 31)] = (bf16)f2bf(v); }
            }
            __syncthreads();
        }
    }
}

constexpr int SCAN_ROWS = 32, SCAN_WGS = NB * 12 * 2;
constexpr int SCH = 16, SSTR = 320 + 4 * SCAN_ROWS;
__device__ __forceinline__ void phase_scan(const Args& a, LAS unsigned char* lds, int bid, int tid, int wave, int lane) {
    OPQ_SI(bid); OPQ_V(tid); OPQ_SI(wave); lane = tid & 63;
    unsigned char* ws = a.ws + opaque0();
    const int hd = bid >> 1, half = bid & 1, b = hd / 12, h = hd - b * 12;
    const int rowl = wave * 4 + (lane >> 4), j = lane & 15;
    LAS float* buf = (LAS float*)lds;
    LAS float* yl = buf + 3 * SCH * SSTR;
    constexpr int SCAN_DUMP = 3 * SCH * SSTR + 2 * SCH * SCAN_ROWS;
    static_assert((SCAN_DUMP + NTHR * 4) * 4 <= 131072, "scan LDS map");
    const size_t m0 = (size_t)b * SEQ;
    GAS float* yp = (GAS float*)(ws + WS_YS) + (m0 + (tid >> 5)) * DRW + h * 64 + half * 32 + (tid & 31);
    const GAS float* src[3]; int dsto[3];
#pragma unroll
    for (int q = 0; q < 3; ++q) { const int i0_ = tid + q * NTHR; const bool act = i0_ < SCH * 80; const int i = act ? i0_ : 0; const int st = i / 80, r = i - st * 80, vec = r >> 4, part = r & 15;
        src[q] = (const GAS float*)(ws + WS_SV + (size_t)vec * SV_STRIDE) + (m0 + st) * DRW + h * 64 + part * 4; dsto[q] = act ? st * SSTR + vec * 64 + part * 4 : SCAN_DUMP + tid * 4; }
    const GAS float* srcv = (const GAS float*)(ws + WS_SV + 5 * SV_STRIDE) + (m0 + (tid >> 5)) * DRW + h * 64 + half * 32 + (tid & 31);
    const GAS float* srcc = (const GAS float*)(ws + WS_SC) + ((m0 + (tid >> 5)) * 12 + h) * 4; const int dstv = (tid >> 5) * SSTR + 320 + (tid & 31) * 4;
    f32x4 ra[3], rb[3]; f32x2 rac, rbc; float rav, rbv;
#define SC_LOAD(R, RC, RV, ck) do { _Pragma("unroll") for (int q = 0; q < 3; ++q) R[q] = *(const GAS f32x4*)(src[q] + (size_t)(ck) * SCH * DRW); RV = srcv[(size_t)(ck) * SCH * DRW]; RC = *(const GAS f32x2*)(srcc + (size_t)(ck) * SCH * 48); } while (0)
#define SC_STORE(R, RC, RV, bo) do { _Pragma("unroll") for (int q = 0; q < 3; ++q) *(LAS f32x4*)(buf + (dsto[q] >= SCAN_DUMP ? 0 : (bo)) + dsto[q]) = R[q]; *(LAS f32x4*)(buf + (bo) + dstv) = (f32x4){RV, RC.x, RC.y, 0.f}; } while (0)
#define SC_YSTORE(ck) do { yp[(size_t)(ck) * SCH * DRW] = yl[((ck) & 1) * SCH * SCAN_ROWS + tid]; } while (0)
#define SC_LDSTEP(X, sb) do { X##kk = *(const LAS f32x4*)((sb) + 4 * j); X##wr = *(const LAS f32x4*)((sb) + 64 + 4 * j); X##w = *(const LAS f32x4*)((sb) + 128 + 4 * j); X##km = *(const LAS f32x4*)((sb) + 192 + 4 * j); \
        X##bb = *(const LAS f32x4*)((sb) + 256 + 4 * j); X##vc = *(const LAS f32x4*)((sb) + 320 + 4 * rowl); } while (0)
#define SC_STEP(X, yslot) do { \
        f32x2 d1 = S01 * (f32x2){X##kk.x, X##kk.y}; d1 = S23 * (f32x2){X##kk.z, X##kk.w} + d1; \
        f32x2 d2 = S01 * (f32x2){X##wr.x, X##wr.y}; d2 = S23 * (f32x2){X##wr.z, X##wr.w} + d2; \
        const float sa = row16_sum(d1.x + d1.y), y0 = row16_sum(d2.x + d2.y); const float v = X##vc.x; \
        const f32x2 t01 = S01 * (f32x2){X##w.x, X##w.y} + (f32x2){X##km.x, X##km.y} * v, t23 = S23 * (f32x2){X##w.z, X##w.w} + (f32x2){X##km.z, X##km.w} * v; \
        S01 = t01 - (f32x2){X##bb.x, X##bb.y} * sa; S23 = t23 - (f32x2){X##bb.z, X##bb.w} * sa; \
        (yslot) = y0 - sa * X##vc.y + v * X##vc.z; } while (0)
#define SC_ADDR(st) ((st) < SCH ? cb + (st) * SSTR : nb + ((st) - SCH) * SSTR)
#define SC_COMPUTE(cb, nb, yo) do { _Pragma("unroll") for (int st = 0; st < SCH; st += 4) { \
            SC_LDSTEP(D, SC_ADDR(st + 3)); SC_STEP(A, (yo)[st * SCAN_ROWS]); \
            SC_LDSTEP(A, SC_ADDR(st + 4)); SC_STEP(B, (yo)[(st + 1) * SCAN_ROWS]); \
            SC_LDSTEP(B, SC_ADDR(st + 5)); SC_STEP(C, (yo)[(st + 2) * SCAN_ROWS]); \
            SC_LDSTEP(C, SC_ADDR(st + 6)); SC_STEP(D, (yo)[(st + 3) * SCAN_ROWS]); } } while (0)
    f32x2 S01 = {0.f, 0.f}, S23 = {0.f, 0.f};
    f32x4 Akk, Awr, Aw, Akm, Abb, Avc, Bkk, Bwr, Bw, Bkm, Bbb, Bvc, Ckk, Cwr, Cw, Ckm, Cbb, Cvc, Dkk, Dwr, Dw, Dkm, Dbb, Dvc;
    constexpr int NCH = SEQ / SCH, BUFF = SCH * SSTR;
    SC_LOAD(ra, rac, rav, 0); SC_STORE(ra, rac, rav, 0); SC_LOAD(ra, rac, rav, 1); __syncthreads();
    SC_LDSTEP(A, buf); SC_LDSTEP(B, buf + SSTR); SC_LDSTEP(C, buf + 2 * SSTR);
    int b0 = 0, b1 = BUFF, b2 = 2 * BUFF;
#pragma unroll 1
    for (int ck = 0; ck < NCH; ck += 2) {
        SC_LOAD(rb, rbc, rbv, ck + 2 < NCH ? ck + 2 : NCH - 1);
        SC_STORE(ra, rac, rav, b1);
        __syncthreads();
        if (ck > 0) SC_YSTORE(ck - 1);
        { const LAS float* cb = buf + b0; const LAS float* nb = buf + b1; SC_COMPUTE(cb, nb, yl + rowl); }
        SC_LOAD(ra, rac, rav, ck + 3 < NCH ? ck + 3 : NCH - 1);
        SC_STORE(rb, rbc, rbv, b2);
        __syncthreads();
        SC_YSTORE(ck);
        { const LAS float* cb = buf + b1; const LAS float* nb = buf + b2; SC_COMPUTE(cb, nb, yl + SCH * SCAN_ROWS + rowl); }
        { const int t0_ = b0; b0 = b2; b2 = b1; b1 = t0_; }
    }
    __syncthreads();
    SC_YSTORE(NCH - 1);
#undef SC_LOAD
#undef SC_STORE
#undef SC_YSTORE
#undef SC_COMPUTE
#undef SC_ADDR
#undef SC_STEP
#undef SC_LDSTEP
}

template <bool WITH_V> __device__ __forceinline__ void dma_tile(LAS unsigned char* RW, const bf16* Kb, int key0, unsigned koff, const bf16* Vt, unsigned voff) {
    const char* kp = (const char*)(Kb + (size_t)key0 * 64) + koff;
#pragma unroll
    for (int q = 0; q < 4; ++q) __builtin_amdgcn_global_load_lds((const unsigned*)(kp + 1024 * q), (LAS unsigned*)(RW + q * 1024), 16, 0, 0);
    if (WITH_V) { const char* vp = (const char*)(Vt + (size_t)(key0 >> 5) * 2048) + voff;
#pragma unroll
        for (int q = 0; q < 4; ++q) __builtin_amdgcn_global_load_lds((const unsigned*)(vp + 1024 * q), (LAS unsigned*)(RW + (4 + q) * 1024), 16, 0, 0); }
}
template <bool WITH_V> __device__ __forceinline__ void read_tile(const LAS unsigned char* RW, unsigned krd, unsigned vrd, bf16x8 (&kf)[4], bf16x8 (&vf)[2][2], bool younger) {
    if (younger) { if (WITH_V) asm volatile("s_waitcnt vmcnt(8)" ::: "memory"); else asm volatile("s_waitcnt vmcnt(4)" ::: "memory"); } else asm volatile("s_waitcnt vmcnt(0)" ::: "memory");
    const int rk = (krd >> 7) & 7, hh = krd & 1;
#pragma unroll
    for (int ks = 0; ks < 4; ++ks) kf[ks] = *(const LAS bf16x8*)(RW + (krd & ~1u) + (((2 * ks + hh) ^ rk) << 4));
    if (WITH_V) {
#pragma unroll
        for (int q = 0; q < 4; ++q) { const int dt = q >> 1, s = q & 1; const unsigned row = (vrd >> 6) + 32 * dt; vf[dt][s] = *(const LAS bf16x8*)(RW + 4096 + row * 64 + ((((2 * hh + s)) ^ ((row >> 2) & 3)) << 4)); } }
    asm volatile("s_waitcnt lgkmcnt(0)" ::: "memory");
}
__device__ __forceinline__ f32x16 qk_tile(const bf16x8 (&kf)[4], const bf16x8 (&qf)[4]) {
    f32x16 S;
#pragma unroll
    for (int i = 0; i < 16; ++i) S[i] = 0.f;
#pragma unroll
    for (int ks = 0; ks < 4; ++ks) S = MFMA32(kf[ks], qf[ks], S);
    return S;
}
__device__ __forceinline__ void pv_tile(const float (&p)[16], const bf16x8 (&vf)[2][2], f32x16 (&O)[2]) {
#pragma unroll
    for (int s = 0; s < 2; ++s) { u32x4 w; w.x = cvtpk(p[8 * s], p[8 * s + 1]); w.y = cvtpk(p[8 * s + 2], p[8 * s + 3]); w.z = cvtpk(p[8 * s + 4], p[8 * s + 5]); w.w = cvtpk(p[8 * s + 6], p[8 * s + 7]);
        const bf16x8 pf = __builtin_bit_cast(bf16x8, w);
#pragma unroll
        for (int dt = 0; dt < 2; ++dt) O[dt] = MFMA32(vf[dt][s], pf, O[dt]); }
}
template <int MODE> __device__ __forceinline__ void att_rest(const f32x16& S, const bf16x8 (&vf)[2][2], int key0, int h, int qp, bool colsel, float& m, float& l, f32x16 (&O)[2]) {
    const int kb = key0 + 4 * h;
    float sv[16]; float tmax = -INFINITY;
#pragma unroll
    for (int i = 0; i < 16; ++i) { const int key = kb + (i & 3) + 8 * (i >> 2); const bool ok = MODE == 2 ? (colsel && key <= qp) : (key <= qp && key >= qp - 511); sv[i] = ok ? S[i] : -INFINITY; tmax = fmaxf(tmax, sv[i]); }
    tmax = half_max(tmax);
    const float mn = fmaxf(m, tmax); const float ms = mn == -INFINITY ? 0.f : mn;
    const float alpha = __builtin_amdgcn_exp2f(m - ms);
    float p[16]; float ps = 0.f;
#pragma unroll
    for (int i = 0; i < 16; ++i) { p[i] = __builtin_amdgcn_exp2f(sv[i] - ms); ps += p[i]; }
    l = l * alpha + half_sum(ps); m = mn;
#pragma unroll
    for (int dt = 0; dt < 2; ++dt)
#pragma unroll
        for (int i = 0; i < 16; ++i) O[dt][i] *= alpha;
    pv_tile(p, vf, O);
}
constexpr int NSA_RING0 = 16384;
static_assert(NSA_RING0 + 8 * 16384 <= LDS_SCRATCH, "attention LDS map");
__device__ __forceinline__ void phase_nsa(const Args& a, int qi, int l, LAS unsigned char* lds, int slot, int lane) {
    OPQ_SI(slot); OPQ_V(lane);
    unsigned char* ws = a.ws + opaque0();
    LAS float* impl = (LAS float*)(lds + slot * 2048);
    LAS unsigned char* RW = lds + NSA_RING0 + slot * 16384;
    const bf16* QR = (const bf16*)(ws + WS_QR); const float* P = (const float*)(ws + WS_P); const float* gate_b = INPTR(a, I_GB) + (size_t)l * 36; bf16* CAT = (bf16*)(ws + WS_CAT);
    unsigned* qctr = (unsigned*)(ws + WS_CTL) + 8192 + 64 * qi;
    const int r = lane & 31, h = lane >> 5, g = r & 3, ql = r >> 2;
    const unsigned koff = (unsigned)((lane >> 3) * 128 + (((lane & 7) ^ ((lane >> 3) & 7)) << 4)), voff = (unsigned)((lane >> 2) * 64 + (((lane & 3) ^ (((lane >> 2) >> 2) & 3)) << 4));
    const unsigned krd = (unsigned)(r * 128) | (unsigned)h, vrd = (unsigned)(r * 64);
    const int myx = (int)(xb_xcc_id() & 7u); int qsel = 0;
    for (;;) {
        int item = 0, qx = 0;
        for (;;) { qx = (myx + qsel) & 7; if (lane == 0) item = (int)atomicAdd(qctr + 8 * qx, 1u); item = __builtin_amdgcn_readfirstlane(item); if (item < 96 * 8 || qsel >= 7) break; ++qsel; }
        if (item >= 96 * 8) break;
        const int up = item >> 3, wave = item & 7, k3 = up / 3, e3 = up - 3 * k3;
        const int bk = e3 < 2 ? qx : 8 + (qx >> 1); const int qt = e3 == 0 ? 63 - 2 * k3 : (e3 == 1 ? 62 - 2 * k3 : 62 - 2 * k3 + (qx & 1));
        const int b = bk / 3, kvh = bk - b * 3;
        const int tile0 = qt * 64, cur = qt; const int qp = tile0 + 8 * wave + ql; const size_t mq = (size_t)b * SEQ + qp; const int head = kvh * 4 + g;
        bf16x8 qf[4];
#pragma unroll
        for (int ks = 0; ks < 4; ++ks) qf[ks] = *(const bf16x8*)(QR + mq * 768 + head * 64 + 16 * ks + 8 * h);
        float g0, g1, g2;
        { const float* gl = P + mq * INP + PO_GL + head * 3; const float* gb = gate_b + head * 3; g0 = sigmoidf_(gl[0] + gb[0]); g1 = sigmoidf_(gl[1] + gb[1]); g2 = sigmoidf_(gl[2] + gb[2]); }
        f32x16 out[2], O[2]; bf16x8 kf[4]; bf16x8 vf[2][2];
#pragma unroll
        for (int dt = 0; dt < 2; ++dt)
#pragma unroll
            for (int i = 0; i < 16; ++i) out[dt][i] = 0.f;
        unsigned long long mymask = (2ull << cur) - 1ull, umask = mymask;
        const int qpw = tile0 + 8 * wave + 7;
        {
            const bf16* Kb = (const bf16*)(ws + WS_KC) + (size_t)(b * 3 + kvh) * NCMPP * 64; const bf16* Vt = (const bf16*)(ws + WS_VCT) + (size_t)(b * 3 + kvh) * 8 * 2048;
            const int nvw = qpw >= 31 ? ((qpw - 31) >> 4) + 1 : 0; const int nvq = qp >= 31 ? ((qp - 31) >> 4) + 1 : 0; const int ntile = (nvw + 31) >> 5;
            const bool need_imp = cur >= 16;
            if (ntile > 0) {
                float m = -INFINITY, ls = 0.f;
                dma_tile<false>(RW, Kb, 0, koff, Vt, voff);
#pragma unroll 1
                for (int kt = 0; kt < ntile; ++kt) { read_tile<false>(RW, krd, vrd, kf, vf, false); if (kt + 1 < ntile) dma_tile<false>(RW, Kb, 32 * (kt + 1), koff, Vt, voff); else dma_tile<true>(RW, Kb, 0, koff, Vt, voff);
                    const f32x16 S = qk_tile(kf, qf);
                    float tmax = -INFINITY; float sv[16];
#pragma unroll
                    for (int i = 0; i < 16; ++i) { const int n = 32 * kt + (i & 3) + 8 * (i >> 2) + 4 * h; sv[i] = n < nvq ? S[i] : -INFINITY; tmax = fmaxf(tmax, sv[i]); }
                    tmax = half_max(tmax); const float mn = fmaxf(m, tmax); const float ms = mn == -INFINITY ? 0.f : mn; float ps = 0.f;
#pragma unroll
                    for (int i = 0; i < 16; ++i) ps += __builtin_amdgcn_exp2f(sv[i] - ms);
                    ls = ls * __builtin_amdgcn_exp2f(m - ms) + half_sum(ps); m = mn; }
                const float ms = m == -INFINITY ? 0.f : m; const float inv = 1.0f / fmaxf(ls, 1.17549435e-38f);
                float carry = 0.f;
#pragma unroll
                for (int dt = 0; dt < 2; ++dt)
#pragma unroll
                    for (int i = 0; i < 16; ++i) O[dt][i] = 0.f;
                if (need_imp) {
#pragma unroll
                    for (int i = 0; i < 8; ++i) impl[i * 64 + lane] = 0.f;
                    WSYNC(); }
#pragma unroll 1
                for (int kt = 0; kt < ntile; ++kt) {
                    read_tile<true>(RW, krd, vrd, kf, vf, false); if (kt + 1 < ntile) dma_tile<true>(RW, Kb, 32 * (kt + 1), koff, Vt, voff);
                    const f32x16 S = qk_tile(kf, qf);
                    float p[16];
#pragma unroll
                    for (int i = 0; i < 16; ++i) { const int n = 32 * kt + (i & 3) + 8 * (i >> 2) + 4 * h; p[i] = n < nvq ? __builtin_amdgcn_exp2f(S[i] - ms) * inv : 0.f; }
                    if (need_imp) {
                        float val[4];
#pragma unroll
                        for (int t = 0; t < 4; ++t) { const float sp = 0.5f * p[4 * t + 3]; const float base = (p[4 * t] + p[4 * t + 1]) + (p[4 * t + 2] + sp); const float rv = other_half(sp, h);
                            val[t] = base + (h ? rv : carry); carry = h ? 0.f : rv; }
#pragma unroll
                        for (int t = 0; t < 4; ++t) { float v = val[t]; v += dpp_f<0xB1>(v); v += dpp_f<0x4E>(v); if (g == 0) impl[ql * 64 + 8 * kt + 2 * t + h] = v; }
                    }
                    pv_tile(p, vf, O);
                }
#pragma unroll
                for (int dt = 0; dt < 2; ++dt)
#pragma unroll
                    for (int i = 0; i < 16; ++i) out[dt][i] = O[dt][i] * g0;
                if (need_imp) {
                    WSYNC();
#pragma unroll 1
                    for (int q = 0; q < 8; ++q) { const float v = impl[q * 64 + lane]; const bool forced = lane == 0 || lane == cur || lane == cur - 1; impl[q * 64 + lane] = lane > cur ? -INFINITY : (forced ? 1e9f : v); }
                    WSYNC();
                    umask = 0ull;
#pragma unroll 1
                    for (int q = 0; q < 8; ++q) { const float sc = impl[q * 64 + lane]; int rank = 0;
#pragma unroll 4
                        for (int i4 = 0; i4 < 16; ++i4) { const f32x4 o = *(const LAS f32x4*)(impl + q * 64 + 4 * i4);
                            rank += (o.x > sc || (o.x == sc && 4 * i4 + 0 < lane)) ? 1 : 0; rank += (o.y > sc || (o.y == sc && 4 * i4 + 1 < lane)) ? 1 : 0;
                            rank += (o.z > sc || (o.z == sc && 4 * i4 + 2 < lane)) ? 1 : 0; rank += (o.w > sc || (o.w == sc && 4 * i4 + 3 < lane)) ? 1 : 0; }
                        const unsigned long long mk = __ballot(lane <= cur && rank < 16);
                        umask |= mk; if (ql == q) mymask = mk; }
                    WSYNC();
                }
            }
        }
        {
            const bf16* Kb = (const bf16*)(ws + WS_KS) + (size_t)(b * 3 + kvh) * SEQ * 64; const bf16* Vt = (const bf16*)(ws + WS_VST) + (size_t)(b * 3 + kvh) * 128 * 2048;
            float m = -INFINITY, ls = 0.f;
#pragma unroll
            for (int dt = 0; dt < 2; ++dt)
#pragma unroll
                for (int i = 0; i < 16; ++i) O[dt][i] = 0.f;
            unsigned long long um = umask; int hf = 0;
#define SEL_NEXT(have, jb, key0) do { have = um != 0ull; if (have) { jb = __builtin_ctzll(um); key0 = 64 * jb + 32 * hf; if (hf == 0 && 64 * jb + 32 <= qpw) hf = 1; else { hf = 0; um &= um - 1ull; } } } while (0)
            bool h0, h1; int j0 = 0, k0 = 0, j1 = 0, k1 = 0, sl = 0;
            SEL_NEXT(h0, j0, k0); if (h0) dma_tile<true>(RW, Kb, k0, koff, Vt, voff);
            SEL_NEXT(h1, j1, k1); if (h1) dma_tile<true>(RW + 8192, Kb, k1, koff, Vt, voff);
#pragma unroll 1
            while (h0) {
                read_tile<true>(RW + sl * 8192, krd, vrd, kf, vf, h1);
                bool h2; int j2 = 0, k2 = 0; SEL_NEXT(h2, j2, k2); if (h2) dma_tile<true>(RW + sl * 8192, Kb, k2, koff, Vt, voff);
                const f32x16 S = qk_tile(kf, qf);
                att_rest<2>(S, vf, k0, h, qp, (mymask >> j0) & 1ull, m, ls, O);
                h0 = h1; j0 = j1; k0 = k1; h1 = h2; j1 = j2; k1 = k2; sl ^= 1;
            }
#undef SEL_NEXT
            const float sc = g1 / fmaxf(ls, 1.17549435e-38f);
#pragma unroll
            for (int dt = 0; dt < 2; ++dt)
#pragma unroll
                for (int i = 0; i < 16; ++i) out[dt][i] += O[dt][i] * sc;
        }
        {
            const bf16* Kb = (const bf16*)(ws + WS_KW) + (size_t)(b * 3 + kvh) * SEQ * 64; const bf16* Vt = (const bf16*)(ws + WS_VWT) + (size_t)(b * 3 + kvh) * 128 * 2048;
            float m = -INFINITY, ls = 0.f;
#pragma unroll
            for (int dt = 0; dt < 2; ++dt)
#pragma unroll
                for (int i = 0; i < 16; ++i) O[dt][i] = 0.f;
            const int q0w = tile0 + 8 * wave; const int lo = q0w - 511 > 0 ? q0w - 511 : 0;
            const int tEnd = (q0w + 7) >> 5; int t = lo >> 5;
            dma_tile<true>(RW, Kb, 32 * t, koff, Vt, voff); if (t + 1 <= tEnd) dma_tile<true>(RW + 8192, Kb, 32 * (t + 1), koff, Vt, voff);
            int sl = 0;
#pragma unroll 1
            for (; t <= tEnd; ++t) {
                read_tile<true>(RW + sl * 8192, krd, vrd, kf, vf, t + 1 <= tEnd);
                if (t + 2 <= tEnd) dma_tile<true>(RW + sl * 8192, Kb, 32 * (t + 2), koff, Vt, voff);
                const f32x16 S = qk_tile(kf, qf);
                att_rest<3>(S, vf, 32 * t, h, qp, true, m, ls, O);
                sl ^= 1;
            }
            const float sc = g2 / fmaxf(ls, 1.17549435e-38f);
            bf16* op = CAT + mq * DM + DRW + DPOOL + head * 64 + 4 * h;
#pragma unroll
            for (int dt = 0; dt < 2; ++dt)
#pragma unroll
                for (int t2 = 0; t2 < 4; ++t2) { u32x2 w; w.x = cvtpk(out[dt][4 * t2] + O[dt][4 * t2] * sc, out[dt][4 * t2 + 1] + O[dt][4 * t2 + 1] * sc); w.y = cvtpk(out[dt][4 * t2 + 2] + O[dt][4 * t2 + 2] * sc, out[dt][4 * t2 + 3] + O[dt][4 * t2 + 3] * sc);
                    *(u32x2*)(op + 32 * dt + 8 * t2) = w; }
        }
    }
}

__device__ __forceinline__ void phase_rwkv_out(const Args& a, int l, int gw, int NGW, int lane) {
    OPQ_SI(gw); OPQ_V(lane);
    unsigned char* ws = a.ws + opaque0(); const float* YS = (const float*)(ws + WS_YS); const float* vV = (const float*)(ws + WS_SV + 5 * SV_STRIDE); const float* vG = (const float*)(ws + WS_G); const float* SC = (const float*)(ws + WS_SC);
    const float* gng = INPTR(a, I_GNG) + (size_t)l * DRW; const float* gnb = INPTR(a, I_GNB) + (size_t)l * DRW; bf16* CAT = (bf16*)(ws + WS_CAT);
    for (int id = gw; id < MTOK * 12; id += NGW) { const int m = id / 12, h = id - m * 12, c = h * 64 + lane; const size_t o = (size_t)m * DRW + c;
        const float y = YS[o]; const float mean = wave_sum(y) * (1.f / 64.f); const float d = y - mean; const float var = wave_sum(d * d) * (1.f / 64.f);
        const float yn = d * (1.f / sqrtf(var + GN_EPS)) * gng[c] + gnb[c]; const float bonus = SC[((size_t)m * 12 + h) * 4 + 2] * vV[o];
        CAT[(size_t)m * DM + c] = (bf16)f2bf((yn + bonus) * vG[o]); }
}

template <int PHMASK> __global__ void __launch_bounds__(NTHR, 2) fwd(Args args) {
    extern __shared__ __attribute__((aligned(16))) unsigned char lds_raw[];
    LAS unsigned char* lds = (LAS unsigned char*)lds_raw;
    const int tid = threadIdx.x, lane = tid & 63, wave = __builtin_amdgcn_readfirstlane(tid >> 6);
    const int G = gridDim.x, bid = blockIdx.x; const int gw = bid * NWAVES + wave, NGW = G * NWAVES;
    unsigned char* ws = args.ws;
    for (int u = tid; u < (LDS_BYTES - LDS_SCRATCH) / 4; u += NTHR) ((LAS unsigned*)(lds + LDS_SCRATCH))[u] = 0u;
    __syncthreads();
    const int lo = args.ph_lo, hi = args.ph_hi;
    XcdBarrier bar; bar.bar = (unsigned*)(ws + WS_CTL) + 4096; bar.x = 0; bar.st = nullptr;
    if (hi - lo > 1) bar = xcd_barrier_post((unsigned*)(ws + WS_CTL) + 4096, (volatile LAS unsigned*)(lds + MISC_OFF) + 8);
#define IN(k) (lo <= (k) && (k) < hi)
#define PHEN(j) (((PHMASK) >> (j)) & 1)
#ifndef REP_MASK
#define REP_MASK 0
#endif
#define SEAM(k) do { if ((k) + 1 < hi) xcd_barrier(bar); } while (0)
    bf16* XB = (bf16*)(ws + WS_XB); bf16* Hb = (bf16*)(ws + WS_H); float* Y = (float*)(ws + WS_Y); float* Pm = (float*)(ws + WS_P); bf16* CAT = (bf16*)(ws + WS_CAT);

    if (PHEN(0) && IN(0)) { phase_prologue(args, bid * NTHR + tid, G * NTHR); SEAM(0); }
    for (int l = 0; l < NLAYER; ++l) {
        const int pb = 1 + 13 * l;
        for (int rep = 0; rep < (((REP_MASK) >> 1) & 1 ? 2 : 1); ++rep) if (PHEN(1) && IN(pb + 0)) { phase_wconv(args, l, lds, gw, NGW, wave, lane); SEAM(pb + 0); }
        for (int rep = 0; rep < (((REP_MASK) >> 2) & 1 ? 2 : 1); ++rep) if (PHEN(2) && IN(pb + 1)) {
            pg8::Gemm g{XB, (const bf16*)(ws + WS_WUP1), MTOK, NUP, DM}; pg8::StaticOrder S; S.init(MTOK, NUP, G, bid); pg8::EpiSwiGLU E{Hb, DFF};
            pg8::gemm_phase<pg8::EpiSwiGLU, pg8::StaticOrder, true, true>(lds, g, S, E); SEAM(pb + 1); }
        for (int rep = 0; rep < (((REP_MASK) >> 3) & 1 ? 2 : 1); ++rep) if (PHEN(3) && IN(pb + 2)) {
            pg8::Gemm g{Hb, (const bf16*)(ws + WS_WDN1), MTOK, DM, DFF}; pg8::StaticOrder S; S.init(MTOK, DM, G, bid); pg8::EpiResid E{l == 0 ? INPTR(args, I_X) : args.out, Y, DM, ALPHA, 0.5f};
            pg8::gemm_phase<pg8::EpiResid, pg8::StaticOrder, true, true>(lds, g, S, E); SEAM(pb + 2); }
        for (int rep = 0; rep < (((REP_MASK) >> 4) & 1 ? 2 : 1); ++rep) if (PHEN(4) && IN(pb + 3)) { phase_ln(Y, INPTR(args, I_LN1G) + (size_t)l * DM, INPTR(args, I_LN1B) + (size_t)l * DM, args.out, XB, gw, NGW, lane); SEAM(pb + 3); }
        for (int rep = 0; rep < (((REP_MASK) >> 5) & 1 ? 2 : 1); ++rep) if (PHEN(5) && IN(pb + 4)) {
            pg8::Gemm g{XB, (const bf16*)(ws + WS_WIN), MTOK, INP, DM}; pg8::StaticOrder S; S.init(MTOK, INP, G, bid); pg8::EpiF32 E{Pm, INP};
            pg8::gemm_phase<pg8::EpiF32, pg8::StaticOrder, true, true>(lds, g, S, E); SEAM(pb + 4); }
        for (int rep = 0; rep < (((REP_MASK) >> 6) & 1 ? 2 : 1); ++rep) if (PHEN(6) && IN(pb + 5)) { phase_m1(args, l, lds, bid, G, tid, wave, lane); SEAM(pb + 5); }
        for (int rep = 0; rep < (((REP_MASK) >> 7) & 1 ? 2 : 1); ++rep) if (PHEN(7) && IN(pb + 6)) { for (int r2 = 0; r2 < (((REP_MASK) >> 20) & 1 ? 2 : 1); ++r2) { if (bid < SCAN_WGS) { phase_scan(args, lds, bid, tid, wave, lane); __syncthreads(); } } for (int r3 = 0; r3 < (((REP_MASK) >> 21) & 1 ? 2 : 1); ++r3) phase_nsa(args, l + 4 * rep + 8 * r3, l, lds, wave, lane); SEAM(pb + 6); }
        for (int rep = 0; rep < (((REP_MASK) >> 8) & 1 ? 2 : 1); ++rep) if (PHEN(8) && IN(pb + 7)) { phase_rwkv_out(args, l, gw, NGW, lane); SEAM(pb + 7); }
        for (int rep = 0; rep < (((REP_MASK) >> 9) & 1 ? 2 : 1); ++rep) if (PHEN(9) && IN(pb + 8)) {
            pg8::Gemm g{CAT, (const bf16*)(ws + WS_WOUT), MTOK, DM, DM}; pg8::StaticOrder S; S.init(MTOK, DM, G, bid); pg8::EpiResid E{args.out, Y, DM, ALPHA, 1.0f};
            pg8::gemm_phase<pg8::EpiResid, pg8::StaticOrder, true, true>(lds, g, S, E); SEAM(pb + 8); }
        for (int rep = 0; rep < (((REP_MASK) >> 10) & 1 ? 2 : 1); ++rep) if (PHEN(10) && IN(pb + 9)) { phase_ln(Y, INPTR(args, I_LN2G) + (size_t)l * DM, INPTR(args, I_LN2B) + (size_t)l * DM, args.out, XB, gw, NGW, lane); SEAM(pb + 9); }
        for (int rep = 0; rep < (((REP_MASK) >> 11) & 1 ? 2 : 1); ++rep) if (PHEN(11) && IN(pb + 10)) {
            pg8::Gemm g{XB, (const bf16*)(ws + WS_WUP2), MTOK, NUP, DM}; pg8::StaticOrder S; S.init(MTOK, NUP, G, bid); pg8::EpiSwiGLU E{Hb, DFF};
            pg8::gemm_phase<pg8::EpiSwiGLU, pg8::StaticOrder, true, true>(lds, g, S, E); SEAM(pb + 10); }
        for (int rep = 0; rep < (((REP_MASK) >> 12) & 1 ? 2 : 1); ++rep) if (PHEN(12) && IN(pb + 11)) {
            pg8::Gemm g{Hb, (const bf16*)(ws + WS_WDN2), MTOK, DM, DFF}; pg8::StaticOrder S; S.init(MTOK, DM, G, bid); pg8::EpiResid E{args.out, Y, DM, ALPHA, 0.5f};
            pg8::gemm_phase<pg8::EpiResid, pg8::StaticOrder, true, true>(lds, g, S, E); SEAM(pb + 11); }
        for (int rep = 0; rep < (((REP_MASK) >> 13) & 1 ? 2 : 1); ++rep) if (PHEN(13) && IN(pb + 12)) { phase_ln(Y, INPTR(args, I_LN3G) + (size_t)l * DM, INPTR(args, I_LN3B) + (size_t)l * DM, args.out, XB, gw, NGW, lane); SEAM(pb + 12); }
    }
#undef IN
#undef SEAM
}

#ifndef ONE_MASK
#define ONE_MASK 0xFFFFF
#endif
#ifndef MK_ONE_LAUNCH
#define MK_ONE_LAUNCH 1
#endif
typedef void (*kern_t)(Args);
extern "C" void kernel_launch(void* const* d_in, const int* in_sizes, int n_in, void* d_out, int out_size, void* d_ws, size_t ws_size, hipStream_t stream) {
    static int grid = 0;
#if MK_ONE_LAUNCH
    static const kern_t kerns[1] = {fwd<ONE_MASK>};
    constexpr int NK = 1;
#else
    static const kern_t kerns[14] = {fwd<1 << 0>, fwd<1 << 1>, fwd<1 << 2>, fwd<1 << 3>, fwd<1 << 4>, fwd<1 << 5>, fwd<1 << 6>, fwd<1 << 7>, fwd<1 << 8>, fwd<1 << 9>, fwd<1 << 10>, fwd<1 << 11>, fwd<1 << 12>, fwd<1 << 13>};
    constexpr int NK = 14;
#endif
    if (grid == 0) {
        if (n_in != 34 || out_size != MTOK * DM || ws_size < WS_END) { fprintf(stderr, "kernel_launch: unexpected shapes (n_in %d, out %d, ws %zu; need ws >= %zu)\n", n_in, out_size, ws_size, (size_t)WS_END); grid = -1; return; }
        int dev = 0, cus = 0;
        if (hipGetDevice(&dev) != hipSuccess || hipDeviceGetAttribute(&cus, hipDeviceAttributeMultiprocessorCount, dev) != hipSuccess) { grid = -1; return; }
        for (int i = 0; i < NK; ++i) if (hipFuncSetAttribute((const void*)kerns[i], hipFuncAttributeMaxDynamicSharedMemorySize, LDS_BYTES) != hipSuccess) { fprintf(stderr, "kernel_launch: hipFuncSetAttribute failed\n"); grid = -1; return; }
        int per_cu = 0;
        if (hipOccupancyMaxActiveBlocksPerMultiprocessor(&per_cu, (const void*)kerns[0], NTHR, LDS_BYTES) != hipSuccess || per_cu < 1) fprintf(stderr, "kernel_launch: occupancy query says %d blocks per CU\n", per_cu);
        (void)hipGetLastError();
        grid = cus;
    }
    if (grid < 0) return;
    (void)hipMemsetAsync((char*)d_ws + WS_CTL, 0, CTL_ZERO_BYTES, stream);
    Args a{};
    for (int i = 0; i < 34; ++i) a.in[i] = (const float*)d_in[i];
    a.out = (float*)d_out; a.ws = (unsigned char*)d_ws;
#if MK_ONE_LAUNCH
    a.ph_lo = 0; a.ph_hi = NPH;
    hipLaunchKernelGGL(kerns[0], dim3(grid), dim3(NTHR), LDS_BYTES, stream, a);
#else
#ifndef HOST_REP
#define HOST_REP 0
#endif
    for (int k = 0; k < NPH; ++k) { a.ph_lo = k; a.ph_hi = k + 1; const int j = k == 0 ? 0 : (k - 1) % 13 + 1;
        for (int rep = 0; rep < (((HOST_REP) >> j) & 1 ? 2 : 1); ++rep) {
            if (rep && j == 7) (void)hipMemsetAsync((char*)d_ws + WS_CTL + (8192 + 64 * ((k - 1) / 13)) * 4, 0, 256, stream);
            hipLaunchKernelGGL(kerns[j], dim3(grid), dim3(NTHR), LDS_BYTES, stream, a); } }
#endif
}
```

Before: 15.45 ms.

## Replace sequential RWKV7 scan with chunked WY-form prep and MFMA chunk scan

Replaces the per-step RWKV7 state scan, which used 96 workgroups, with two stages. A parallel prep phase builds per-16-token chunk records (cumulative decays, Gram matrices, triangular inverse, bf16 operands) in workspace. A sequential chunk scan then updates state with MFMA on one wave per workgroup, overlapped with NSA attention on the remaining waves. The attention softmax/masking helper is also reworked. This adds a phase and a large workspace record buffer, and brings bf16 rounding into the state recurrence, which risks accuracy drift and trades scan latency against extra memory traffic.

```diff
diff --git a/kernel.hip b/kernel.hip
--- a/kernel.hip
+++ b/kernel.hip
@@ -213,7 +213,7 @@
 constexpr int NCMP = 255, NCMPP = 256;
 constexpr float ALPHA = 1.6817928305074290f;
 constexpr float LN_EPS = 1e-5f, GN_EPS = 64e-5f;
-constexpr int NPH = 1 + 13 * NLAYER;
+constexpr int NPH = 1 + 14 * NLAYER;
 
 constexpr size_t MiB = 1u << 20;
 constexpr size_t WS_CTL = 0, CTL_ZERO_BYTES = 1 * MiB;
@@ -238,7 +238,8 @@
 constexpr size_t WS_SW = 1069 * MiB;
 constexpr size_t WS_W2T = WS_SW, WS_A2T = WS_W2T + 768 * 64 * 2, WS_G2T = WS_A2T + 768 * 64 * 2, WS_PWT = WS_G2T + 768 * 128 * 2;
 constexpr size_t WS_W1T = WS_PWT + 4 * 128 * 128 * 2, WS_W2CT = WS_W1T + 2 * 256 * 2048 * 2, WS_CBIAS = WS_W2CT + 2 * 64 * 256 * 2;
-constexpr size_t WS_END = 1073 * MiB;
+constexpr size_t WS_SPREC = 1073 * MiB;
+constexpr size_t SPREC_BYTES = 15360, WS_END = WS_SPREC + (size_t)NB * 12 * 256 * SPREC_BYTES + MiB;
 static_assert(WS_CBIAS + 2 * 256 * 4 <= WS_END, "small weights map");
 
 constexpr int LDS_SCRATCH = 147456;
@@ -633,73 +634,146 @@
     }
 }
 
-constexpr int SCAN_ROWS = 32, SCAN_WGS = NB * 12 * 2;
-constexpr int SCH = 16, SSTR = 320 + 4 * SCAN_ROWS;
-__device__ __forceinline__ void phase_scan(const Args& a, LAS unsigned char* lds, int bid, int tid, int wave, int lane) {
-    OPQ_SI(bid); OPQ_V(tid); OPQ_SI(wave); lane = tid & 63;
+constexpr int SPX = 72;
+__device__ __forceinline__ void phase_scan_prep(const Args& a, LAS unsigned char* lds, int gw, int NGW, int wave, int lane) {
+    OPQ_SI(gw); OPQ_SI(wave); OPQ_V(lane);
     unsigned char* ws = a.ws + opaque0();
-    const int hd = bid >> 1, half = bid & 1, b = hd / 12, h = hd - b * 12;
-    const int rowl = wave * 4 + (lane >> 4), j = lane & 15;
-    LAS float* buf = (LAS float*)lds;
-    LAS float* yl = buf + 3 * SCH * SSTR;
-    constexpr int SCAN_DUMP = 3 * SCH * SSTR + 2 * SCH * SCAN_ROWS;
-    static_assert((SCAN_DUMP + NTHR * 4) * 4 <= 131072, "scan LDS map");
-    const size_t m0 = (size_t)b * SEQ;
-    GAS float* yp = (GAS float*)(ws + WS_YS) + (m0 + (tid >> 5)) * DRW + h * 64 + half * 32 + (tid & 31);
-    const GAS float* src[3]; int dsto[3];
-#pragma unroll
-    for (int q = 0; q < 3; ++q) { const int i0_ = tid + q * NTHR; const bool act = i0_ < SCH * 80; const int i = act ? i0_ : 0; const int st = i / 80, r = i - st * 80, vec = r >> 4, part = r & 15;
-        src[q] = (const GAS float*)(ws + WS_SV + (size_t)vec * SV_STRIDE) + (m0 + st) * DRW + h * 64 + part * 4; dsto[q] = act ? st * SSTR + vec * 64 + part * 4 : SCAN_DUMP + tid * 4; }
-    const GAS float* srcv = (const GAS float*)(ws + WS_SV + 5 * SV_STRIDE) + (m0 + (tid >> 5)) * DRW + h * 64 + half * 32 + (tid & 31);
-    const GAS float* srcc = (const GAS float*)(ws + WS_SC) + ((m0 + (tid >> 5)) * 12 + h) * 4; const int dstv = (tid >> 5) * SSTR + 320 + (tid & 31) * 4;
-    f32x4 ra[3], rb[3]; f32x2 rac, rbc; float rav, rbv;
-#define SC_LOAD(R, RC, RV, ck) do { _Pragma("unroll") for (int q = 0; q < 3; ++q) R[q] = *(const GAS f32x4*)(src[q] + (size_t)(ck) * SCH * DRW); RV = srcv[(size_t)(ck) * SCH * DRW]; RC = *(const GAS f32x2*)(srcc + (size_t)(ck) * SCH * 48); } while (0)
-#define SC_STORE(R, RC, RV, bo) do { _Pragma("unroll") for (int q = 0; q < 3; ++q) *(LAS f32x4*)(buf + (dsto[q] >= SCAN_DUMP ? 0 : (bo)) + dsto[q]) = R[q]; *(LAS f32x4*)(buf + (bo) + dstv) = (f32x4){RV, RC.x, RC.y, 0.f}; } while (0)
-#define SC_YSTORE(ck) do { yp[(size_t)(ck) * SCH * DRW] = yl[((ck) & 1) * SCH * SCAN_ROWS + tid]; } while (0)
-#define SC_LDSTEP(X, sb) do { X##kk = *(const LAS f32x4*)((sb) + 4 * j); X##wr = *(const LAS f32x4*)((sb) + 64 + 4 * j); X##w = *(const LAS f32x4*)((sb) + 128 + 4 * j); X##km = *(const LAS f32x4*)((sb) + 192 + 4 * j); \
-        X##bb = *(const LAS f32x4*)((sb) + 256 + 4 * j); X##vc = *(const LAS f32x4*)((sb) + 320 + 4 * rowl); } while (0)
-#define SC_STEP(X, yslot) do { \
-        f32x2 d1 = S01 * (f32x2){X##kk.x, X##kk.y}; d1 = S23 * (f32x2){X##kk.z, X##kk.w} + d1; \
-        f32x2 d2 = S01 * (f32x2){X##wr.x, X##wr.y}; d2 = S23 * (f32x2){X##wr.z, X##wr.w} + d2; \
-        const float sa = row16_sum(d1.x + d1.y), y0 = row16_sum(d2.x + d2.y); const float v = X##vc.x; \
-        const f32x2 t01 = S01 * (f32x2){X##w.x, X##w.y} + (f32x2){X##km.x, X##km.y} * v, t23 = S23 * (f32x2){X##w.z, X##w.w} + (f32x2){X##km.z, X##km.w} * v; \
-        S01 = t01 - (f32x2){X##bb.x, X##bb.y} * sa; S23 = t23 - (f32x2){X##bb.z, X##bb.w} * sa; \
-        (yslot) = y0 - sa * X##vc.y + v * X##vc.z; } while (0)
-#define SC_ADDR(st) ((st) < SCH ? cb + (st) * SSTR : nb + ((st) - SCH) * SSTR)
-#define SC_COMPUTE(cb, nb, yo) do { _Pragma("unroll") for (int st = 0; st < SCH; st += 4) { \
-            SC_LDSTEP(D, SC_ADDR(st + 3)); SC_STEP(A, (yo)[st * SCAN_ROWS]); \
-            SC_LDSTEP(A, SC_ADDR(st + 4)); SC_STEP(B, (yo)[(st + 1) * SCAN_ROWS]); \
-            SC_LDSTEP(B, SC_ADDR(st + 5)); SC_STEP(C, (yo)[(st + 2) * SCAN_ROWS]); \
-            SC_LDSTEP(C, SC_ADDR(st + 6)); SC_STEP(D, (yo)[(st + 3) * SCAN_ROWS]); } } while (0)
-    f32x2 S01 = {0.f, 0.f}, S23 = {0.f, 0.f};
-    f32x4 Akk, Awr, Aw, Akm, Abb, Avc, Bkk, Bwr, Bw, Bkm, Bbb, Bvc, Ckk, Cwr, Cw, Ckm, Cbb, Cvc, Dkk, Dwr, Dw, Dkm, Dbb, Dvc;
-    constexpr int NCH = SEQ / SCH, BUFF = SCH * SSTR;
-    SC_LOAD(ra, rac, rav, 0); SC_STORE(ra, rac, rav, 0); SC_LOAD(ra, rac, rav, 1); __syncthreads();
-    SC_LDSTEP(A, buf); SC_LDSTEP(B, buf + SSTR); SC_LDSTEP(C, buf + 2 * SSTR);
-    int b0 = 0, b1 = BUFF, b2 = 2 * BUFF;
+    LAS unsigned char* wl = lds + wave * 16384;
+    LAS bf16* XA = (LAS bf16*)wl; LAS bf16* XR = XA + 16 * SPX; LAS bf16* XB_ = XR + 16 * SPX; LAS bf16* XK = XB_ + 16 * SPX;
+    LAS float* GB = (LAS float*)(wl + 4 * 16 * SPX * 2); LAS float* GK = GB + 256; LAS float* HB = GK + 256; LAS float* HK = HB + 256; LAS float* NM = HK + 256;
+    const int r = lane & 31, h = lane >> 5;
+    const GAS float* vKK = (const GAS float*)(ws + WS_SV); const GAS float* vWR = (const GAS float*)(ws + WS_SV + SV_STRIDE); const GAS float* vW = (const GAS float*)(ws + WS_SV + 2 * SV_STRIDE);
+    const GAS float* vKM = (const GAS float*)(ws + WS_SV + 3 * SV_STRIDE); const GAS float* vBB = (const GAS float*)(ws + WS_SV + 4 * SV_STRIDE); const GAS float* vV = (const GAS float*)(ws + WS_SV + 5 * SV_STRIDE);
 #pragma unroll 1
-    for (int ck = 0; ck < NCH; ck += 2) {
-        SC_LOAD(rb, rbc, rbv, ck + 2 < NCH ? ck + 2 : NCH - 1);
-        SC_STORE(ra, rac, rav, b1);
-        __syncthreads();
-        if (ck > 0) SC_YSTORE(ck - 1);
-        { const LAS float* cb = buf + b0; const LAS float* nb = buf + b1; SC_COMPUTE(cb, nb, yl + rowl); }
-        SC_LOAD(ra, rac, rav, ck + 3 < NCH ? ck + 3 : NCH - 1);
-        SC_STORE(rb, rbc, rbv, b2);
-        __syncthreads();
-        SC_YSTORE(ck);
-        { const LAS float* cb = buf + b1; const LAS float* nb = buf + b2; SC_COMPUTE(cb, nb, yl + SCH * SCAN_ROWS + rowl); }
-        { const int t0_ = b0; b0 = b2; b2 = b1; b1 = t0_; }
-    }
-    __syncthreads();
-    SC_YSTORE(NCH - 1);
-#undef SC_LOAD
-#undef SC_STORE
-#undef SC_YSTORE
-#undef SC_COMPUTE
-#undef SC_ADDR
-#undef SC_STEP
-#undef SC_LDSTEP
+    for (int item = gw; item < NB * 12 * 256; item += NGW) {
+        const int hd = item >> 8, c = item & 255, b = hd / 12, hh = hd - b * 12;
+        const size_t o0 = ((size_t)b * SEQ + 16 * c) * DRW + hh * 64 + lane;
+        GAS unsigned char* rec = (GAS unsigned char*)(ws + WS_SPREC) + (size_t)item * SPREC_BYTES;
+        float al[16], rh[16], be[16], ka[16], vv[16]; float g = 1.f;
+#pragma unroll
+        for (int t = 0; t < 16; ++t) { const size_t o = o0 + (size_t)t * DRW; const float w = vW[o], kk = vKK[o], bb = vBB[o], km = vKM[o], wr = vWR[o]; vv[t] = vV[o];
+            al[t] = g * kk; rh[t] = g * wr; g *= w; const float ig = 1.0f / g; be[t] = bb * ig; ka[t] = km * ig; }
+#pragma unroll
+        for (int t = 0; t < 16; ++t) { XA[t * SPX + lane] = (bf16)f2bf(al[t]); XR[t * SPX + lane] = (bf16)f2bf(rh[t]); XB_[t * SPX + lane] = (bf16)f2bf(be[t]); XK[t * SPX + lane] = (bf16)f2bf(ka[t]); }
+#pragma unroll
+        for (int hp = 0; hp < 2; ++hp) {
+            u32x4 wb, wk, wv;
+            wb.x = cvtpk(be[4 * hp + 0], be[4 * hp + 1]); wb.y = cvtpk(be[4 * hp + 2], be[4 * hp + 3]); wb.z = cvtpk(be[8 + 4 * hp + 0], be[8 + 4 * hp + 1]); wb.w = cvtpk(be[8 + 4 * hp + 2], be[8 + 4 * hp + 3]);
+            wk.x = cvtpk(ka[4 * hp + 0], ka[4 * hp + 1]); wk.y = cvtpk(ka[4 * hp + 2], ka[4 * hp + 3]); wk.z = cvtpk(ka[8 + 4 * hp + 0], ka[8 + 4 * hp + 1]); wk.w = cvtpk(ka[8 + 4 * hp + 2], ka[8 + 4 * hp + 3]);
+            wv.x = cvtpk(vv[4 * hp + 0], vv[4 * hp + 1]); wv.y = cvtpk(vv[4 * hp + 2], vv[4 * hp + 3]); wv.z = cvtpk(vv[8 + 4 * hp + 0], vv[8 + 4 * hp + 1]); wv.w = cvtpk(vv[8 + 4 * hp + 2], vv[8 + 4 * hp + 3]);
+            *(GAS u32x4*)(rec + 4096 + ((h * 2 + hp) * 32 + r) * 16) = wb; *(GAS u32x4*)(rec + 6144 + ((h * 2 + hp) * 32 + r) * 16) = wk;
+            *(GAS u32x4*)(rec + 9216 + h * 3072 + 2048 + (hp * 32 + r) * 16) = wv; }
+        *(GAS float*)(rec + 8704 + ((h * 2 + ((r >> 2) & 1)) * 16 + (r & 3) + 4 * (r >> 3)) * 4) = g;
+        WSYNC();
+        const bool lo16 = r < 16; const bf16x8 zf = {0, 0, 0, 0, 0, 0, 0, 0};
+#define SP_GRAM(X1, X2, OUT, INCL) do { f32x16 D; _Pragma("unroll") for (int i = 0; i < 16; ++i) D[i] = 0.f; \
+            _Pragma("unroll") for (int ks = 0; ks < 4; ++ks) { const bf16x8 fa = lo16 ? *(const LAS bf16x8*)(X1 + r * SPX + 16 * ks + 8 * h) : zf, fb = lo16 ? *(const LAS bf16x8*)(X2 + r * SPX + 16 * ks + 8 * h) : zf; D = MFMA32(fa, fb, D); } \
+            if (lo16) { _Pragma("unroll") for (int i = 0; i < 8; ++i) { const int t = (i & 3) + 8 * (i >> 2) + 4 * h; OUT[t * 16 + r] = (INCL ? r <= t : r < t) ? D[i] : 0.f; } } } while (0)
+        SP_GRAM(XA, XB_, GB, false); SP_GRAM(XA, XK, GK, false); SP_GRAM(XR, XB_, HB, true); SP_GRAM(XR, XK, HK, true);
+#undef SP_GRAM
+        WSYNC();
+        { const int cc = lane & 15; float n[16];
+#pragma unroll
+            for (int t = 0; t < 16; ++t) { float acc = t == cc ? 1.f : 0.f;
+#pragma unroll
+                for (int s2 = 0; s2 < t; ++s2) acc -= GB[t * 16 + s2] * n[s2];
+                n[t] = acc; }
+            if (lane < 16) {
+#pragma unroll
+                for (int t = 0; t < 16; ++t) NM[t * 16 + cc] = n[t]; } }
+        if (lo16) { u32x4 w_; const LAS float* hr = HB + r * 16 + 4 * h;
+            w_.x = cvtpk(hr[0], hr[1]); w_.y = cvtpk(hr[2], hr[3]); w_.z = cvtpk(hr[8], hr[9]); w_.w = cvtpk(hr[10], hr[11]); *(GAS u32x4*)(rec + 8192 + (h * 16 + r) * 16) = w_; }
+        WSYNC();
+        { float ap[16];
+#pragma unroll
+            for (int t = 0; t < 16; ++t) { float acc = 0.f;
+#pragma unroll
+                for (int s2 = 0; s2 <= t; ++s2) acc = fmaf(NM[t * 16 + s2], al[s2], acc);
+                ap[t] = acc; }
+#pragma unroll
+            for (int t = 0; t < 16; ++t) XA[t * SPX + lane] = (bf16)f2bf(ap[t]); }
+        WSYNC();
+        if (lo16) {
+#pragma unroll
+            for (int ks = 0; ks < 4; ++ks) { const LAS bf16* pa = XA + r * SPX + 16 * ks + 4 * h; const LAS bf16* pr = XR + r * SPX + 16 * ks + 4 * h;
+                const u32x2 a0 = *(const LAS u32x2*)pa, a1 = *(const LAS u32x2*)(pa + 8), r0 = *(const LAS u32x2*)pr, r1 = *(const LAS u32x2*)(pr + 8);
+                *(GAS u32x4*)(rec + ((ks * 2 + h) * 16 + r) * 16) = (u32x4){a0.x, a0.y, a1.x, a1.y}; *(GAS u32x4*)(rec + 2048 + ((ks * 2 + h) * 16 + r) * 16) = (u32x4){r0.x, r0.y, r1.x, r1.y}; } }
+        { float wq[16], p1[16], yk[16];
+#pragma unroll
+            for (int t = 0; t < 16; ++t) { float acc = 0.f, acy = 0.f;
+#pragma unroll
+                for (int s2 = 0; s2 <= t; ++s2) { if (s2 < t) acc = fmaf(GK[t * 16 + s2], vv[s2], acc); acy = fmaf(HK[t * 16 + s2], vv[s2], acy); }
+                wq[t] = acc; yk[t] = acy; }
+#pragma unroll
+            for (int t = 0; t < 16; ++t) { float acc = 0.f;
+#pragma unroll
+                for (int s2 = 0; s2 <= t; ++s2) acc = fmaf(NM[t * 16 + s2], wq[s2], acc);
+                p1[t] = acc; }
+            GAS unsigned char* rv = rec + 9216 + h * 3072;
+#pragma unroll
+            for (int hq = 0; hq < 2; ++hq) { u32x4 wp, wy;
+                wp.x = cvtpk(p1[4 * hq + 0], p1[4 * hq + 1]); wp.y = cvtpk(p1[4 * hq + 2], p1[4 * hq + 3]); wp.z = cvtpk(p1[8 + 4 * hq + 0], p1[8 + 4 * hq + 1]); wp.w = cvtpk(p1[8 + 4 * hq + 2], p1[8 + 4 * hq + 3]);
+                wy.x = cvtpk(yk[4 * hq + 0], yk[4 * hq + 1]); wy.y = cvtpk(yk[4 * hq + 2], yk[4 * hq + 3]); wy.z = cvtpk(yk[8 + 4 * hq + 0], yk[8 + 4 * hq + 1]); wy.w = cvtpk(yk[8 + 4 * hq + 2], yk[8 + 4 * hq + 3]);
+                *(GAS u32x4*)(rv + (hq * 32 + r) * 16) = wp; *(GAS u32x4*)(rv + 1024 + (hq * 32 + r) * 16) = wy; } }
+        WSYNC();
+    }
+}
+__device__ __forceinline__ void scan_seq(const Args& a, LAS unsigned char* lds, int grp, int lane) {
+    OPQ_SI(grp); OPQ_V(lane);
+    __builtin_amdgcn_s_setprio(3);
+    unsigned char* ws = a.ws + opaque0();
+    const int hd = grp % 48, vt = grp / 48, b = hd / 12, hh = hd - b * 12;
+    const int r = lane & 31, h = lane >> 5; const bool lo16 = r < 16;
+    LAS unsigned char* RS = lds + 16384;
+    const GAS unsigned char* recs = (const GAS unsigned char*)(ws + WS_SPREC) + (size_t)hd * 256 * SPREC_BYTES;
+    GAS float* yp = (GAS float*)(ws + WS_YS) + (size_t)b * SEQ * DRW + hh * 64 + 32 * vt + r;
+    const bf16x8 zf = {0, 0, 0, 0, 0, 0, 0, 0};
+    f32x16 T0, T1;
+#pragma unroll
+    for (int i = 0; i < 16; ++i) { T0[i] = 0.f; T1[i] = 0.f; }
+#define SQ_DMA(slot, ck) do { const GAS unsigned char* rp_ = recs + (size_t)(ck) * SPREC_BYTES + lane * 16; LAS unsigned char* ls_ = RS + (slot) * 12288; \
+        _Pragma("unroll") for (int q = 0; q < 9; ++q) __builtin_amdgcn_global_load_lds((const unsigned*)(rp_ + 1024 * q), (LAS unsigned*)(ls_ + 1024 * q), 16, 0, 0); \
+        _Pragma("unroll") for (int q = 0; q < 3; ++q) __builtin_amdgcn_global_load_lds((const unsigned*)(rp_ + 9216 + 3072 * vt + 1024 * q), (LAS unsigned*)(ls_ + 9216 + 1024 * q), 16, 0, 0); } while (0)
+    SQ_DMA(0, 0); SQ_DMA(1, 1);
+#pragma unroll 1
+    for (int ck = 0; ck < 256; ++ck) {
+        const LAS unsigned char* L = RS + (ck & 1) * 12288;
+        if (ck == 0) asm volatile("s_waitcnt vmcnt(12)" ::: "memory"); else if (ck + 1 < 256) asm volatile("s_waitcnt vmcnt(20)" ::: "memory"); else asm volatile("s_waitcnt vmcnt(0)" ::: "memory");
+        bf16x8 tb[4];
+#pragma unroll
+        for (int s2 = 0; s2 < 2; ++s2) { u32x4 w0, w1;
+            w0.x = cvtpk(T0[8 * s2], T0[8 * s2 + 1]); w0.y = cvtpk(T0[8 * s2 + 2], T0[8 * s2 + 3]); w0.z = cvtpk(T0[8 * s2 + 4], T0[8 * s2 + 5]); w0.w = cvtpk(T0[8 * s2 + 6], T0[8 * s2 + 7]);
+            w1.x = cvtpk(T1[8 * s2], T1[8 * s2 + 1]); w1.y = cvtpk(T1[8 * s2 + 2], T1[8 * s2 + 3]); w1.z = cvtpk(T1[8 * s2 + 4], T1[8 * s2 + 5]); w1.w = cvtpk(T1[8 * s2 + 6], T1[8 * s2 + 7]);
+            tb[s2] = __builtin_bit_cast(bf16x8, w0); tb[2 + s2] = __builtin_bit_cast(bf16x8, w1); }
+        f32x16 aU, aY;
+#pragma unroll
+        for (int i = 0; i < 16; ++i) { aU[i] = 0.f; aY[i] = 0.f; }
+        { const u32x4 yk = *(const LAS u32x4*)(L + 9216 + 1024 + lane * 16);
+            aY[0] = __builtin_bit_cast(float, yk.x << 16); aY[1] = __builtin_bit_cast(float, yk.x & 0xffff0000u); aY[2] = __builtin_bit_cast(float, yk.y << 16); aY[3] = __builtin_bit_cast(float, yk.y & 0xffff0000u);
+            aY[4] = __builtin_bit_cast(float, yk.z << 16); aY[5] = __builtin_bit_cast(float, yk.z & 0xffff0000u); aY[6] = __builtin_bit_cast(float, yk.w << 16); aY[7] = __builtin_bit_cast(float, yk.w & 0xffff0000u); }
+#pragma unroll
+        for (int ks = 0; ks < 4; ++ks) { const bf16x8 fa = lo16 ? *(const LAS bf16x8*)(L + ((ks * 2 + h) * 16 + r) * 16) : zf, fr = lo16 ? *(const LAS bf16x8*)(L + 2048 + ((ks * 2 + h) * 16 + r) * 16) : zf;
+            aU = MFMA32(fa, tb[ks], aU); aY = MFMA32(fr, tb[ks], aY); }
+        bf16x8 ub;
+        { const u32x4 p1 = *(const LAS u32x4*)(L + 9216 + lane * 16); float u[8];
+            u[0] = -aU[0] - __builtin_bit_cast(float, p1.x << 16); u[1] = -aU[1] - __builtin_bit_cast(float, p1.x & 0xffff0000u); u[2] = -aU[2] - __builtin_bit_cast(float, p1.y << 16); u[3] = -aU[3] - __builtin_bit_cast(float, p1.y & 0xffff0000u);
+            u[4] = -aU[4] - __builtin_bit_cast(float, p1.z << 16); u[5] = -aU[5] - __builtin_bit_cast(float, p1.z & 0xffff0000u); u[6] = -aU[6] - __builtin_bit_cast(float, p1.w << 16); u[7] = -aU[7] - __builtin_bit_cast(float, p1.w & 0xffff0000u);
+            u32x4 w_; w_.x = cvtpk(u[0], u[1]); w_.y = cvtpk(u[2], u[3]); w_.z = cvtpk(u[4], u[5]); w_.w = cvtpk(u[6], u[7]); ub = __builtin_bit_cast(bf16x8, w_); }
+        { const bf16x8 fh = lo16 ? *(const LAS bf16x8*)(L + 8192 + (h * 16 + r) * 16) : zf; aY = MFMA32(fh, ub, aY); }
+        { const bf16x8 fv = *(const LAS bf16x8*)(L + 9216 + 2048 + lane * 16);
+            const bf16x8 b0 = *(const LAS bf16x8*)(L + 4096 + lane * 16), b1 = *(const LAS bf16x8*)(L + 4096 + 1024 + lane * 16), k0 = *(const LAS bf16x8*)(L + 6144 + lane * 16), k1 = *(const LAS bf16x8*)(L + 6144 + 1024 + lane * 16);
+            T0 = MFMA32(b0, ub, T0); T1 = MFMA32(b1, ub, T1); T0 = MFMA32(k0, fv, T0); T1 = MFMA32(k1, fv, T1);
+#pragma unroll
+            for (int q = 0; q < 4; ++q) { const f32x4 g0 = *(const LAS f32x4*)(L + 8704 + (h * 16 + 4 * q) * 4), g1 = *(const LAS f32x4*)(L + 8704 + ((2 + h) * 16 + 4 * q) * 4);
+                T0[4 * q] *= g0.x; T0[4 * q + 1] *= g0.y; T0[4 * q + 2] *= g0.z; T0[4 * q + 3] *= g0.w; T1[4 * q] *= g1.x; T1[4 * q + 1] *= g1.y; T1[4 * q + 2] *= g1.z; T1[4 * q + 3] *= g1.w; } }
+#pragma unroll
+        for (int i = 0; i < 8; ++i) yp[((size_t)ck * 16 + (i & 3) + 8 * (i >> 2) + 4 * h) * DRW] = aY[i];
+        asm volatile("s_waitcnt lgkmcnt(0)" ::: "memory");
+        if (ck + 2 < 256) SQ_DMA(ck & 1, ck + 2);
+    }
+#undef SQ_DMA
+    asm volatile("s_waitcnt vmcnt(0)" ::: "memory");
+    __builtin_amdgcn_s_setprio(0);
 }
 
 template <bool WITH_V> __device__ __forceinline__ void dma_tile(LAS unsigned char* RW, const bf16* Kb, int key0, unsigned koff, const bf16* Vt, unsigned voff) {
@@ -735,22 +809,26 @@
 #pragma unroll
         for (int dt = 0; dt < 2; ++dt) O[dt] = MFMA32(vf[dt][s], pf, O[dt]); }
 }
-template <int MODE> __device__ __forceinline__ void att_rest(const f32x16& S, const bf16x8 (&vf)[2][2], int key0, int h, int qp, bool colsel, float& m, float& l, f32x16 (&O)[2]) {
-    const int kb = key0 + 4 * h;
-    float sv[16]; float tmax = -INFINITY;
-#pragma unroll
-    for (int i = 0; i < 16; ++i) { const int key = kb + (i & 3) + 8 * (i >> 2); const bool ok = MODE == 2 ? (colsel && key <= qp) : (key <= qp && key >= qp - 511); sv[i] = ok ? S[i] : -INFINITY; tmax = fmaxf(tmax, sv[i]); }
-    tmax = half_max(tmax);
-    const float mn = fmaxf(m, tmax); const float ms = mn == -INFINITY ? 0.f : mn;
-    const float alpha = __builtin_amdgcn_exp2f(m - ms);
+__device__ __forceinline__ void att_rest(f32x16& S, const bf16x8 (&vf)[2][2], int key0, int h, bool masked, int klo, int khi, bool colsel, float& m, float& l, f32x16 (&O)[2]) {
+    if (masked) { const int kb = key0 + 4 * h;
+#pragma unroll
+        for (int i = 0; i < 16; ++i) { const int key = kb + (i & 3) + 8 * (i >> 2); S[i] = (key <= khi && key >= klo) ? S[i] : -INFINITY; } }
+    float tmax = fmaxf(fmaxf(fmaxf(S[0], S[1]), fmaxf(S[2], S[3])), fmaxf(fmaxf(S[4], S[5]), fmaxf(S[6], S[7])));
+    tmax = fmaxf(tmax, fmaxf(fmaxf(fmaxf(S[8], S[9]), fmaxf(S[10], S[11])), fmaxf(fmaxf(S[12], S[13]), fmaxf(S[14], S[15]))));
+    tmax = half_max(tmax); tmax = colsel ? tmax : -INFINITY;
+    if (__builtin_amdgcn_ballot_w64(tmax > m + 8.0f) != 0ull) {
+        const float mn = fmaxf(m, tmax); const float ms = mn == -INFINITY ? 0.f : mn; const float alpha = __builtin_amdgcn_exp2f(m - ms);
+        l *= alpha; m = mn;
+#pragma unroll
+        for (int dt = 0; dt < 2; ++dt)
+#pragma unroll
+            for (int i = 0; i < 16; ++i) O[dt][i] *= alpha;
+    }
+    float msx = m == -INFINITY ? 0.f : m; msx = colsel ? msx : INFINITY;
     float p[16]; float ps = 0.f;
 #pragma unroll
-    for (int i = 0; i < 16; ++i) { p[i] = __builtin_amdgcn_exp2f(sv[i] - ms); ps += p[i]; }
-    l = l * alpha + half_sum(ps); m = mn;
-#pragma unroll
-    for (int dt = 0; dt < 2; ++dt)
-#pragma unroll
-        for (int i = 0; i < 16; ++i) O[dt][i] *= alpha;
+    for (int i = 0; i < 16; ++i) { p[i] = __builtin_amdgcn_exp2f(S[i] - msx); ps += p[i]; }
+    l += half_sum(ps);
     pv_tile(p, vf, O);
 }
 constexpr int NSA_RING0 = 16384;
@@ -868,8 +946,8 @@
             while (h0) {
                 read_tile<true>(RW + sl * 8192, krd, vrd, kf, vf, h1);
                 bool h2; int j2 = 0, k2 = 0; SEL_NEXT(h2, j2, k2); if (h2) dma_tile<true>(RW + sl * 8192, Kb, k2, koff, Vt, voff);
-                const f32x16 S = qk_tile(kf, qf);
-                att_rest<2>(S, vf, k0, h, qp, (mymask >> j0) & 1ull, m, ls, O);
+                f32x16 S = qk_tile(kf, qf);
+                att_rest(S, vf, k0, h, j0 == cur, -0x7fffffff, qp, (mymask >> j0) & 1ull, m, ls, O);
                 h0 = h1; j0 = j1; k0 = k1; h1 = h2; j1 = j2; k1 = k2; sl ^= 1;
             }
 #undef SEL_NEXT
@@ -894,8 +972,8 @@
             for (; t <= tEnd; ++t) {
                 read_tile<true>(RW + sl * 8192, krd, vrd, kf, vf, t + 1 <= tEnd);
                 if (t + 2 <= tEnd) dma_tile<true>(RW + sl * 8192, Kb, 32 * (t + 2), koff, Vt, voff);
-                const f32x16 S = qk_tile(kf, qf);
-                att_rest<3>(S, vf, 32 * t, h, qp, true, m, ls, O);
+                f32x16 S = qk_tile(kf, qf);
+                att_rest(S, vf, 32 * t, h, !(32 * t >= q0w + 7 - 511 && 32 * t + 31 <= q0w), qp - 511, qp, true, m, ls, O);
                 sl ^= 1;
             }
             const float sc = g2 / fmaxf(ls, 1.17549435e-38f);
@@ -940,7 +1018,7 @@
 
     if (PHEN(0) && IN(0)) { phase_prologue(args, bid * NTHR + tid, G * NTHR); SEAM(0); }
     for (int l = 0; l < NLAYER; ++l) {
-        const int pb = 1 + 13 * l;
+        const int pb = 1 + 14 * l;
         for (int rep = 0; rep < (((REP_MASK) >> 1) & 1 ? 2 : 1); ++rep) if (PHEN(1) && IN(pb + 0)) { phase_wconv(args, l, lds, gw, NGW, wave, lane); SEAM(pb + 0); }
         for (int rep = 0; rep < (((REP_MASK) >> 2) & 1 ? 2 : 1); ++rep) if (PHEN(2) && IN(pb + 1)) {
             pg8::Gemm g{XB, (const bf16*)(ws + WS_WUP1), MTOK, NUP, DM}; pg8::StaticOrder S; S.init(MTOK, NUP, G, bid); pg8::EpiSwiGLU E{Hb, DFF};
@@ -953,19 +1031,20 @@
             pg8::Gemm g{XB, (const bf16*)(ws + WS_WIN), MTOK, INP, DM}; pg8::StaticOrder S; S.init(MTOK, INP, G, bid); pg8::EpiF32 E{Pm, INP};
             pg8::gemm_phase<pg8::EpiF32, pg8::StaticOrder, true, true>(lds, g, S, E); SEAM(pb + 4); }
         for (int rep = 0; rep < (((REP_MASK) >> 6) & 1 ? 2 : 1); ++rep) if (PHEN(6) && IN(pb + 5)) { phase_m1(args, l, lds, bid, G, tid, wave, lane); SEAM(pb + 5); }
-        for (int rep = 0; rep < (((REP_MASK) >> 7) & 1 ? 2 : 1); ++rep) if (PHEN(7) && IN(pb + 6)) { for (int r2 = 0; r2 < (((REP_MASK) >> 20) & 1 ? 2 : 1); ++r2) { if (bid < SCAN_WGS) { phase_scan(args, lds, bid, tid, wave, lane); __syncthreads(); } } for (int r3 = 0; r3 < (((REP_MASK) >> 21) & 1 ? 2 : 1); ++r3) phase_nsa(args, l + 4 * rep + 8 * r3, l, lds, wave, lane); SEAM(pb + 6); }
-        for (int rep = 0; rep < (((REP_MASK) >> 8) & 1 ? 2 : 1); ++rep) if (PHEN(8) && IN(pb + 7)) { phase_rwkv_out(args, l, gw, NGW, lane); SEAM(pb + 7); }
-        for (int rep = 0; rep < (((REP_MASK) >> 9) & 1 ? 2 : 1); ++rep) if (PHEN(9) && IN(pb + 8)) {
+        for (int rep = 0; rep < (((REP_MASK) >> 7) & 1 ? 2 : 1); ++rep) if (PHEN(7) && IN(pb + 6)) { phase_scan_prep(args, lds, gw, NGW, wave, lane); SEAM(pb + 6); }
+        for (int rep = 0; rep < (((REP_MASK) >> 8) & 1 ? 2 : 1); ++rep) if (PHEN(8) && IN(pb + 7)) { for (int r2 = 0; r2 < (((REP_MASK) >> 20) & 1 ? 2 : 1); ++r2) { if (bid < 96 && wave == 0) scan_seq(args, lds, bid, lane); } for (int r3 = 0; r3 < (((REP_MASK) >> 21) & 1 ? 2 : 1); ++r3) if (!(bid < 96 && wave == 1)) phase_nsa(args, l + 4 * rep + 8 * r3, l, lds, wave, lane); SEAM(pb + 7); }
+        for (int rep = 0; rep < (((REP_MASK) >> 9) & 1 ? 2 : 1); ++rep) if (PHEN(9) && IN(pb + 8)) { phase_rwkv_out(args, l, gw, NGW, lane); SEAM(pb + 8); }
+        for (int rep = 0; rep < (((REP_MASK) >> 10) & 1 ? 2 : 1); ++rep) if (PHEN(10) && IN(pb + 9)) {
             pg8::Gemm g{CAT, (const bf16*)(ws + WS_WOUT), MTOK, DM, DM}; pg8::StaticOrder S; S.init(MTOK, DM, G, bid); pg8::EpiResid E{args.out, Y, DM, ALPHA, 1.0f};
-            pg8::gemm_phase<pg8::EpiResid, pg8::StaticOrder, true, true>(lds, g, S, E); SEAM(pb + 8); }
-        for (int rep = 0; rep < (((REP_MASK) >> 10) & 1 ? 2 : 1); ++rep) if (PHEN(10) && IN(pb + 9)) { phase_ln(Y, INPTR(args, I_LN2G) + (size_t)l * DM, INPTR(args, I_LN2B) + (size_t)l * DM, args.out, XB, gw, NGW, lane); SEAM(pb + 9); }
-        for (int rep = 0; rep < (((REP_MASK) >> 11) & 1 ? 2 : 1); ++rep) if (PHEN(11) && IN(pb + 10)) {
+            pg8::gemm_phase<pg8::EpiResid, pg8::StaticOrder, true, true>(lds, g, S, E); SEAM(pb + 9); }
+        for (int rep = 0; rep < (((REP_MASK) >> 11) & 1 ? 2 : 1); ++rep) if (PHEN(11) && IN(pb + 10)) { phase_ln(Y, INPTR(args, I_LN2G) + (size_t)l * DM, INPTR(args, I_LN2B) + (size_t)l * DM, args.out, XB, gw, NGW, lane); SEAM(pb + 10); }
+        for (int rep = 0; rep < (((REP_MASK) >> 12) & 1 ? 2 : 1); ++rep) if (PHEN(12) && IN(pb + 11)) {
             pg8::Gemm g{XB, (const bf16*)(ws + WS_WUP2), MTOK, NUP, DM}; pg8::StaticOrder S; S.init(MTOK, NUP, G, bid); pg8::EpiSwiGLU E{Hb, DFF};
-            pg8::gemm_phase<pg8::EpiSwiGLU, pg8::StaticOrder, true, true>(lds, g, S, E); SEAM(pb + 10); }
-        for (int rep = 0; rep < (((REP_MASK) >> 12) & 1 ? 2 : 1); ++rep) if (PHEN(12) && IN(pb + 11)) {
+            pg8::gemm_phase<pg8::EpiSwiGLU, pg8::StaticOrder, true, true>(lds, g, S, E); SEAM(pb + 11); }
+        for (int rep = 0; rep < (((REP_MASK) >> 13) & 1 ? 2 : 1); ++rep) if (PHEN(13) && IN(pb + 12)) {
             pg8::Gemm g{Hb, (const bf16*)(ws + WS_WDN2), MTOK, DM, DFF}; pg8::StaticOrder S; S.init(MTOK, DM, G, bid); pg8::EpiResid E{args.out, Y, DM, ALPHA, 0.5f};
-            pg8::gemm_phase<pg8::EpiResid, pg8::StaticOrder, true, true>(lds, g, S, E); SEAM(pb + 11); }
-        for (int rep = 0; rep < (((REP_MASK) >> 13) & 1 ? 2 : 1); ++rep) if (PHEN(13) && IN(pb + 12)) { phase_ln(Y, INPTR(args, I_LN3G) + (size_t)l * DM, INPTR(args, I_LN3B) + (size_t)l * DM, args.out, XB, gw, NGW, lane); SEAM(pb + 12); }
+            pg8::gemm_phase<pg8::EpiResid, pg8::StaticOrder, true, true>(lds, g, S, E); SEAM(pb + 12); }
+        for (int rep = 0; rep < (((REP_MASK) >> 14) & 1 ? 2 : 1); ++rep) if (PHEN(14) && IN(pb + 13)) { phase_ln(Y, INPTR(args, I_LN3G) + (size_t)l * DM, INPTR(args, I_LN3B) + (size_t)l * DM, args.out, XB, gw, NGW, lane); SEAM(pb + 13); }
     }
 #undef IN
 #undef SEAM
@@ -984,8 +1063,8 @@
     static const kern_t kerns[1] = {fwd<ONE_MASK>};
     constexpr int NK = 1;
 #else
-    static const kern_t kerns[14] = {fwd<1 << 0>, fwd<1 << 1>, fwd<1 << 2>, fwd<1 << 3>, fwd<1 << 4>, fwd<1 << 5>, fwd<1 << 6>, fwd<1 << 7>, fwd<1 << 8>, fwd<1 << 9>, fwd<1 << 10>, fwd<1 << 11>, fwd<1 << 12>, fwd<1 << 13>};
-    constexpr int NK = 14;
+    static const kern_t kerns[15] = {fwd<1 << 0>, fwd<1 << 1>, fwd<1 << 2>, fwd<1 << 3>, fwd<1 << 4>, fwd<1 << 5>, fwd<1 << 6>, fwd<1 << 7>, fwd<1 << 8>, fwd<1 << 9>, fwd<1 << 10>, fwd<1 << 11>, fwd<1 << 12>, fwd<1 << 13>, fwd<1 << 14>};
+    constexpr int NK = 15;
 #endif
     if (grid == 0) {
         if (n_in != 34 || out_size != MTOK * DM || ws_size < WS_END) { fprintf(stderr, "kernel_launch: unexpected shapes (n_in %d, out %d, ws %zu; need ws >= %zu)\n", n_in, out_size, ws_size, (size_t)WS_END); grid = -1; return; }
@@ -1009,9 +1088,9 @@
 #ifndef HOST_REP
 #define HOST_REP 0
 #endif
-    for (int k = 0; k < NPH; ++k) { a.ph_lo = k; a.ph_hi = k + 1; const int j = k == 0 ? 0 : (k - 1) % 13 + 1;
+    for (int k = 0; k < NPH; ++k) { a.ph_lo = k; a.ph_hi = k + 1; const int j = k == 0 ? 0 : (k - 1) % 14 + 1;
         for (int rep = 0; rep < (((HOST_REP) >> j) & 1 ? 2 : 1); ++rep) {
-            if (rep && j == 7) (void)hipMemsetAsync((char*)d_ws + WS_CTL + (8192 + 64 * ((k - 1) / 13)) * 4, 0, 256, stream);
+            if (rep && j == 8) (void)hipMemsetAsync((char*)d_ws + WS_CTL + (8192 + 64 * ((k - 1) / 14)) * 4, 0, 256, stream);
             hipLaunchKernelGGL(kerns[j], dim3(grid), dim3(NTHR), LDS_BYTES, stream, a); } }
 #endif
 }
```

After: 14.77 ms. 4.3% less time.
